# Kernel optimization log

Measured on AMD Instinct MI355X. Metric: run time of the kernel, lower is better.

The kernel has to match this reference:

```python
import jax, jax.numpy as jnp
from jax import lax

D_MODEL = 2048
BATCH = 1
SEQ = 8192
DEPTH = 4

GRID_W = 64
CTX_LEN = 256
N_FG = 4
FG_W = 256
F_WIDTH = N_FG * FG_W
N_HEADS = 16
N_KV_HEADS = 2
HEAD_DIM = 64
Q_GROUP = N_HEADS // N_KV_HEADS
ATT_WIDTH = N_HEADS * HEAD_DIM
KV_WIDTH = N_KV_HEADS * HEAD_DIM
WINDOW = 128
BLOCK = 128
ROPE_BASE = 10000.0
FA_IN = F_WIDTH + ATT_WIDTH + 2 * KV_WIDTH
FA_OUT = F_WIDTH + ATT_WIDTH
D_RNN = D_MODEL
N_RNN_BLOCKS = 8
RNN_BLOCK = D_RNN // N_RNN_BLOCKS
CONV_W = 4
CONV_LEFT = 2
LRU_C = 8.0
D_FF = 5632
FFN_CONV_W = 3
FFN_CONV_LEFT = 1
N_MOD = 6
EPS = 1e-6
NEG_INF = -1e30
N_FA = (DEPTH + 1) // 2
N_RG = DEPTH // 2


def rmsnorm(x, g):
    xf = x.astype(jnp.float32)
    r = lax.rsqrt(jnp.mean(xf * xf, axis=-1, keepdims=True) + EPS)
    return (xf * r).astype(x.dtype) * g


def modulate(h, shift, scale):
    return h * (1 + scale) + shift


def dwconv(x, w, b, left):
    k_w = w.shape[0]
    n = x.shape[1]
    xp = jnp.pad(x, ((0, 0), (left, k_w - 1 - left), (0, 0)))
    y = xp[:, 0:n] * w[0] + b
    for k in range(1, k_w):
        y = y + xp[:, k:k + n] * w[k]
    return y


def _rope_axis(t, pos):
    f = t.shape[-1] // 2
    inv = ROPE_BASE ** (-jnp.arange(f, dtype=jnp.float32) / f)
    ang = pos.astype(jnp.float32)[:, None] * inv[None, :]
    cos = jnp.cos(ang)[:, None, :].astype(t.dtype)
    sin = jnp.sin(ang)[:, None, :].astype(t.dtype)
    t1, t2 = t[..., :f], t[..., f:]
    return jnp.concatenate([t1 * cos - t2 * sin, t1 * sin + t2 * cos], axis=-1)


def rope_2d(t, row_ids, col_ids):
    half = t.shape[-1] // 2
    return jnp.concatenate([_rope_axis(t[..., :half], row_ids), _rope_axis(t[..., half:], col_ids)], axis=-1)


def fourier_mix(u):
    b, n, _ = u.shape
    ug = u.reshape(b, n, N_FG, FG_W).astype(jnp.float32)
    y = jnp.fft.fft2(ug, axes=(1, 3), norm='ortho').real
    return y.reshape(b, n, F_WIDTH).astype(u.dtype)


def _split_fa(u):
    b, n = u.shape[:2]
    f = u[..., :F_WIDTH]
    q = u[..., F_WIDTH:F_WIDTH + ATT_WIDTH].reshape(b, n, N_HEADS, HEAD_DIM)
    k = u[..., F_WIDTH + ATT_WIDTH:F_WIDTH + ATT_WIDTH + KV_WIDTH].reshape(b, n, N_KV_HEADS, HEAD_DIM)
    v = u[..., F_WIDTH + ATT_WIDTH + KV_WIDTH:].reshape(b, n, N_KV_HEADS, HEAD_DIM)
    return f, q, k, v


def _window_mask(nb):
    q_pos = jnp.arange(nb)[:, None, None] * BLOCK + jnp.arange(BLOCK)[None, :, None]
    k_pos = (jnp.arange(nb)[:, None, None] - 1) * BLOCK + jnp.arange(3 * BLOCK)[None, None, :]
    return (jnp.abs(k_pos - q_pos) <= WINDOW) & (k_pos >= 0) & (k_pos < nb * BLOCK)


def _latent_attention(q, k, v, kc, vc, sink):
    b, s = q.shape[:2]
    nb = s // BLOCK
    n_ctx = kc.shape[1]
    qb = (q * HEAD_DIM ** -0.5).reshape(b, nb, BLOCK, N_KV_HEADS, Q_GROUP, HEAD_DIM)

    def bands(t):
        tp = jnp.pad(t, ((0, 0), (BLOCK, BLOCK), (0, 0), (0, 0))).reshape(b, nb + 2, BLOCK, N_KV_HEADS, HEAD_DIM)
        return jnp.concatenate([tp[:, :-2], tp[:, 1:-1], tp[:, 2:]], axis=2)

    kw, vw = bands(k), bands(v)
    s_win = jnp.einsum('bnqkgd,bnskd->bnkgqs', qb, kw).astype(jnp.float32)
    s_win = jnp.where(_window_mask(nb)[None, :, None, None], s_win, NEG_INF)
    s_ctx = jnp.einsum('bnqkgd,bckd->bnkgqc', qb, kc).astype(jnp.float32)
    sink_col = jnp.broadcast_to(sink.astype(jnp.float32).reshape(1, 1, N_KV_HEADS, Q_GROUP, 1, 1), s_win.shape[:-1] + (1,))
    p = jax.nn.softmax(jnp.concatenate([s_win, s_ctx, sink_col], axis=-1), axis=-1)
    p_win = p[..., :3 * BLOCK].astype(v.dtype)
    p_ctx = p[..., 3 * BLOCK:3 * BLOCK + n_ctx].astype(v.dtype)
    o = jnp.einsum('bnkgqs,bnskd->bnqkgd', p_win, vw) + jnp.einsum('bnkgqc,bckd->bnqkgd', p_ctx, vc)
    return o.reshape(b, s, ATT_WIDTH)


def _context_attention(qc, kc, vc, sink):
    b, n_ctx = qc.shape[:2]
    qs = (qc * HEAD_DIM ** -0.5).reshape(b, n_ctx, N_KV_HEADS, Q_GROUP, HEAD_DIM)
    s = jnp.einsum('bqkgd,bckd->bkgqc', qs, kc).astype(jnp.float32)
    sink_col = jnp.broadcast_to(sink.astype(jnp.float32).reshape(1, N_KV_HEADS, Q_GROUP, 1, 1), s.shape[:-1] + (1,))
    p = jax.nn.softmax(jnp.concatenate([s, sink_col], axis=-1), axis=-1)[..., :n_ctx].astype(vc.dtype)
    o = jnp.einsum('bkgqc,bckd->bqkgd', p, vc)
    return o.reshape(b, n_ctx, ATT_WIDTH)


def fourier_attn_mixer(h_lat, h_ctx, w_in, w_out, sink, row_ids, col_ids, ctx_out):
    f, q, k, v = _split_fa(h_lat @ w_in)
    fc, qc, kc, vc = _split_fa(h_ctx @ w_in)
    q = rope_2d(q, row_ids, col_ids)
    k = rope_2d(k, row_ids, col_ids)
    y_lat = jnp.concatenate([fourier_mix(f), _latent_attention(q, k, v, kc, vc, sink)], axis=-1) @ w_out
    y_ctx = None
    if ctx_out:
        y_ctx = jnp.concatenate([fourier_mix(fc), _context_attention(qc, kc, vc, sink)], axis=-1) @ w_out
    return y_lat, y_ctx


def _rglru_gates(xs, w_a, b_a, w_i, b_i, lam):
    b, n = xs.shape[:2]
    xb = xs.reshape(b, n, N_RNN_BLOCKS, RNN_BLOCK)
    r = jax.nn.sigmoid(jnp.einsum('blhi,hij->blhj', xb, w_a.astype(jnp.float32)).reshape(b, n, D_RNN) + b_a.astype(jnp.float32))
    i = jax.nn.sigmoid(jnp.einsum('blhi,hij->blhj', xb, w_i.astype(jnp.float32)).reshape(b, n, D_RNN) + b_i.astype(jnp.float32))
    log_a = -LRU_C * r * jax.nn.softplus(-lam.astype(jnp.float32))
    a = jnp.exp(log_a)
    gx = jnp.sqrt(-jnp.expm1(2.0 * log_a)) * (i * xs)
    return a, gx


def _linear_scan(a, gx, h0, reverse):
    def combine(e1, e2):
        a1, b1 = e1
        a2, b2 = e2
        return a1 * a2, a2 * b1 + b2
    a_cum, b_cum = lax.associative_scan(combine, (a, gx), reverse=reverse, axis=1)
    return b_cum + a_cum * h0[:, None, :]


def rglru_mixer(h_lat, h_ctx, w_in, conv_w, conv_b, w_a, b_a, w_i, b_i, lam, w_out, ctx_out):
    gate, xs = jnp.split(h_lat @ w_in, 2, axis=-1)
    xs_c = h_ctx @ w_in[:, D_RNN:]
    xs = dwconv(xs, conv_w, conv_b, CONV_LEFT).astype(jnp.float32)
    xs_c = dwconv(xs_c, conv_w, conv_b, CONV_LEFT).astype(jnp.float32)
    b = xs_c.shape[0]
    h_dirs, hc_dirs = [], []
    for d, reverse in enumerate((False, True)):
        a, gx = _rglru_gates(xs, w_a[d], b_a[d], w_i[d], b_i[d], lam[d])
        ac, gxc = _rglru_gates(xs_c, w_a[d], b_a[d], w_i[d], b_i[d], lam[d])
        hc = _linear_scan(ac, gxc, jnp.zeros((b, D_RNN), jnp.float32), reverse)
        h0 = hc[:, 0] if reverse else hc[:, -1]
        h_dirs.append(_linear_scan(a, gx, h0, reverse))
        hc_dirs.append(hc)
    y = (h_dirs[0] + h_dirs[1]).astype(h_lat.dtype) * jax.nn.gelu(gate)
    y_lat = y @ w_out
    y_ctx = None
    if ctx_out:
        gate_c = h_ctx @ w_in[:, :D_RNN]
        y_ctx = ((hc_dirs[0] + hc_dirs[1]).astype(h_ctx.dtype) * jax.nn.gelu(gate_c)) @ w_out
    return y_lat, y_ctx


def conv_ffn(h, w_up, conv_w, conv_b, w_down):
    u = dwconv(h @ w_up, conv_w, conv_b, FFN_CONV_LEFT)
    g, v = jnp.split(u, 2, axis=-1)
    return (jax.nn.silu(g) * v) @ w_down


def setup_inputs(seed: int = 0) -> dict:
    key = jax.random.key(seed)
    ks = jax.random.split(key, 32)
    f32 = jnp.float32

    def nrm(k, shape, scale):
        return jax.random.normal(k, shape, f32) * scale

    D = D_MODEL
    u = jax.random.uniform(ks[18], (N_RG, 2, D_RNN), f32, 0.9, 0.999)
    s = u ** (1.0 / LRU_C)
    return {
        'x': nrm(ks[0], (BATCH, SEQ, D), 1.0),
        'c': nrm(ks[1], (BATCH, D), 1.0),
        'ctx': nrm(ks[2], (BATCH, CTX_LEN, D), 1.0),
        'c_ctx': nrm(ks[3], (D,), 1.0),
        'w_mod': nrm(ks[4], (DEPTH, D, N_MOD * D), 0.5 * D ** -0.5),
        'b_mod': nrm(ks[5], (DEPTH, N_MOD * D), 0.02),
        'g_mix': 1.0 + nrm(ks[6], (DEPTH, D), 0.02),
        'g_ffn': 1.0 + nrm(ks[7], (DEPTH, D), 0.02),
        'fa_w_in': nrm(ks[8], (N_FA, D, FA_IN), D ** -0.5),
        'fa_w_out': nrm(ks[9], (N_FA, FA_OUT, D), FA_OUT ** -0.5),
        'attn_sink': nrm(ks[10], (N_FA, N_HEADS), 0.5),
        'rg_w_in': nrm(ks[11], (N_RG, D, 2 * D_RNN), D ** -0.5),
        'rg_conv_w': nrm(ks[12], (N_RG, CONV_W, D_RNN), CONV_W ** -0.5),
        'rg_conv_b': nrm(ks[13], (N_RG, D_RNN), 0.02),
        'rg_w_a': nrm(ks[14], (N_RG, 2, N_RNN_BLOCKS, RNN_BLOCK, RNN_BLOCK), RNN_BLOCK ** -0.5),
        'rg_b_a': nrm(ks[15], (N_RG, 2, D_RNN), 0.02),
        'rg_w_i': nrm(ks[16], (N_RG, 2, N_RNN_BLOCKS, RNN_BLOCK, RNN_BLOCK), RNN_BLOCK ** -0.5),
        'rg_b_i': nrm(ks[17], (N_RG, 2, D_RNN), 0.02),
        'rg_lambda': jnp.log(s) - jnp.log1p(-s),
        'rg_w_out': nrm(ks[19], (N_RG, D_RNN, D), D_RNN ** -0.5),
        'ffn_w_up': nrm(ks[20], (DEPTH, D, 2 * D_FF), D ** -0.5),
        'ffn_conv_w': nrm(ks[21], (DEPTH, FFN_CONV_W, 2 * D_FF), FFN_CONV_W ** -0.5),
        'ffn_conv_b': nrm(ks[22], (DEPTH, 2 * D_FF), 0.02),
        'ffn_w_down': nrm(ks[23], (DEPTH, D_FF, D), D_FF ** -0.5),
        'g_final': 1.0 + nrm(ks[24], (D,), 0.02),
    }


def reference(x, c, ctx, c_ctx, w_mod, b_mod, g_mix, g_ffn, fa_w_in, fa_w_out, attn_sink,
              rg_w_in, rg_conv_w, rg_conv_b, rg_w_a, rg_b_a, rg_w_i, rg_b_i, rg_lambda, rg_w_out,
              ffn_w_up, ffn_conv_w, ffn_conv_b, ffn_w_down, g_final):
    n = x.shape[1]
    rows = n // GRID_W
    row_ids = jnp.repeat(jnp.arange(rows, dtype=jnp.int32), GRID_W)
    col_ids = jnp.tile(jnp.arange(GRID_W, dtype=jnp.int32), rows)
    x_lat, x_ctx = x, ctx
    s_lat = jax.nn.silu(c)
    s_ctx = jax.nn.silu(c_ctx)[None]
    for layer in range(DEPTH):
        ctx_out = layer < DEPTH - 1
        mod_lat = (s_lat @ w_mod[layer] + b_mod[layer])[:, None, :]
        mod_ctx = (s_ctx @ w_mod[layer] + b_mod[layer])[:, None, :]
        sh_m, sc_m, gt_m, sh_f, sc_f, gt_f = jnp.split(mod_lat, N_MOD, axis=-1)
        csh_m, csc_m, cgt_m, csh_f, csc_f, cgt_f = jnp.split(mod_ctx, N_MOD, axis=-1)
        h_lat = modulate(rmsnorm(x_lat, g_mix[layer]), sh_m, sc_m)
        h_ctx = modulate(rmsnorm(x_ctx, g_mix[layer]), csh_m, csc_m)
        i = layer // 2
        if layer % 2 == 0:
            y_lat, y_ctx = fourier_attn_mixer(h_lat, h_ctx, fa_w_in[i], fa_w_out[i], attn_sink[i],
                                              row_ids, col_ids, ctx_out)
        else:
            y_lat, y_ctx = rglru_mixer(h_lat, h_ctx, rg_w_in[i], rg_conv_w[i], rg_conv_b[i], rg_w_a[i], rg_b_a[i],
                                       rg_w_i[i], rg_b_i[i], rg_lambda[i], rg_w_out[i], ctx_out)
        x_lat = x_lat + gt_m * y_lat
        h_lat = modulate(rmsnorm(x_lat, g_ffn[layer]), sh_f, sc_f)
        x_lat = x_lat + gt_f * conv_ffn(h_lat, ffn_w_up[layer], ffn_conv_w[layer], ffn_conv_b[layer], ffn_w_down[layer])
        if ctx_out:
            x_ctx = x_ctx + cgt_m * y_ctx
            h_ctx = modulate(rmsnorm(x_ctx, g_ffn[layer]), csh_f, csc_f)
            x_ctx = x_ctx + cgt_f * conv_ffn(h_ctx, ffn_w_up[layer], ffn_conv_w[layer], ffn_conv_b[layer], ffn_w_down[layer])
    return rmsnorm(x_lat, g_final)
```

## Files before the change

kernel.hip:

```cpp
#include <hip/hip_runtime.h>
#include <cstdio>
#include <cstdint>
#include <cmath>

#ifndef PROBE
#define PROBE 0
#endif
#ifndef MK_ONE_LAUNCH
#define MK_ONE_LAUNCH 1
#endif

namespace pg8 {
#define PG8_LAS __attribute__((address_space(3)))
typedef unsigned short bf16_t;
typedef short bf16x8 __attribute__((ext_vector_type(8)));
typedef float f32x4 __attribute__((ext_vector_type(4)));
typedef unsigned u32x4 __attribute__((ext_vector_type(4)));
typedef unsigned u32x2 __attribute__((ext_vector_type(2)));
constexpr int BM = 256, BK = 64, HALF = 128, HTB = HALF * BK * 2, STAGE_BYTES = 8 * HTB, NXCD = 8, WGM = 4;

__host__ __device__ __forceinline__ int lds_byte(int r, int c) { const int st = (r >> 4) * 2 + (c >> 5), rr = r & 15, cc = c & 31, ob = rr * 64 + cc * 2; return st * 1024 + (ob ^ (((ob >> 9) & 1) << 5)); }
__host__ __device__ __forceinline__ void stage_rc(int b, int& R, int& C) { const int st = b / 1024, sb = b % 1024, swz = sb ^ (((sb >> 9) & 1) << 5); R = (st >> 1) * 16 + swz / 64; C = (st & 1) * 32 + (swz % 64) / 2; }
__host__ __device__ __forceinline__ int perm32(int rho) { const int n = rho >> 4, i = rho & 15; return 8 * (i >> 2) + 4 * n + (i & 3); }

struct Unit { int pm, pn, pb, k0, nt, ks, par; };
struct Gemm { const bf16_t* A; const bf16_t* Bt; int lda, ldb, K; long sA, sB;
    int rmB; long hsB, tsB, tsA; };
__device__ __forceinline__ Gemm mk_gemm(const bf16_t* A, const bf16_t* Bt, int lda, int ldb, int K, long sA, long sB) { Gemm g; g.A = A; g.Bt = Bt; g.lda = lda; g.ldb = ldb; g.K = K; g.sA = sA; g.sB = sB; g.rmB = 1; g.hsB = (long)HALF * ldb * 2; g.tsB = 2 * g.hsB; g.tsA = (long)BM * lda * 2; return g; }

template <bool SPLIT> struct OrderT {
    int nM, nN, nB, nwg, G, c, ntf;
    int nx, xpm, xN, xK, xpb;
    __device__ __forceinline__ void init(int nM_, int nN_, int nB_, int G_, int c_, int K_) { nM = nM_; nN = nN_; nB = nB_; nwg = nM * nN * nB; G = G_; c = c_; ntf = K_ / BK; nx = 0; xpm = 0; xN = 1; xK = 0; xpb = 0; }
    __device__ __forceinline__ void extra(int nslices, int pm_, int nN_, int K_, int pb_ = 0) { nx = nslices * nN_; xpm = pm_; xN = nN_; xK = K_; xpb = pb_; }
    __device__ __forceinline__ bool next(int i, Unit& u) const {
        const long L = (long)i * G + c; if (L >= nwg + (SPLIT ? nx : 0)) return false;
        const bool ex = SPLIT && L >= nwg;
        const int sidx = ex ? (int)L - nwg : 0;
        int wgid = ex ? 0 : (int)L; { const int q = nwg / NXCD, r = nwg % NXCD, xcd = wgid % NXCD, off = wgid / NXCD; wgid = (xcd < r ? xcd * (q + 1) : r * (q + 1) + (xcd - r) * q) + off; }
        const int per = nM * nN; const int pb_ = wgid / per; const int w = wgid % per;
        const int nig = WGM * nN, gid = w / nig, fm = gid * WGM, gsz = (nM - fm) < WGM ? (nM - fm) : WGM;
        const int pm_ = fm + ((w % nig) % gsz), pn_ = (w % nig) / gsz;
        const int xn = SPLIT ? xN : 1;
        u.pm = ex ? xpm : pm_; u.pn = ex ? sidx % xn : pn_; u.pb = ex ? (SPLIT ? xpb : 0) : pb_;
        u.ks = ex ? sidx / xn : -1; u.k0 = ex ? (sidx / xn) * xK : 0; u.nt = ex ? xK / BK : ntf;
        return true;
    }
};
typedef OrderT<false> Order; typedef OrderT<true> OrderSplit;

__device__ __forceinline__ unsigned cvt_pk_bf16(float lo, float hi) { unsigned r; asm volatile("v_cvt_pk_bf16_f32 %0, %1, %2" : "=v"(r) : "v"(lo), "v"(hi)); return r; }

template <class Epi> __device__ __forceinline__ constexpr auto permA_sel(int R, int) -> decltype(Epi::PERMA, int()) { return Epi::PERMA ? ((R & ~63) | ((R & 15) << 2) | ((R >> 4) & 3)) : R; }
template <class Epi> __device__ __forceinline__ constexpr int permA_sel(int R, long) { return R; }
template <class Epi> __device__ __forceinline__ constexpr int permA(int R) { return permA_sel<Epi>(R, 0); }
template <class Epi> __device__ __forceinline__ constexpr auto has_pref(int) -> decltype(Epi::PREFETCH, bool()) { return Epi::PREFETCH; }
template <class Epi> __device__ __forceinline__ constexpr bool has_pref(long) { return false; }
template <class Epi, bool ALIGN_EPI, class Sched>
__device__ __forceinline__ void gemm_phase(PG8_LAS unsigned char* lds, const Gemm g, const Sched& S, const Epi& E, int wv) {
    int lz = 0; asm volatile("" : "+v"(lz)); const int lane = (int)__builtin_amdgcn_mbcnt_hi(~0u, __builtin_amdgcn_mbcnt_lo(~0u, (unsigned)lz)), tid = wv * 64 + lane;
    const int wid = wv, wr = wid >> 2, wc = wid & 3, fr = lane & 15, fq = lane >> 4;
    const __attribute__((address_space(1))) bf16_t* gAg = (const __attribute__((address_space(1))) bf16_t*)g.A; const __attribute__((address_space(1))) bf16_t* gBg = (const __attribute__((address_space(1))) bf16_t*)g.Bt; asm volatile("" : "+s"(gAg), "+s"(gBg));
    const bf16_t* gA = (const bf16_t*)gAg; const bf16_t* gB = (const bf16_t*)gBg;
    unsigned voffA[2], voffB[2];
#pragma unroll
    for (int i = 0; i < 2; ++i) { int R, C; stage_rc(tid * 16 + i * 8192, R, C); const int Rb = Epi::PERM ? ((R & ~31) + perm32(R & 31)) : R;
        const int Ra = permA<Epi>(R); voffA[i] = (unsigned)(Ra * g.lda + C) * 2u; voffB[i] = (unsigned)(Rb * g.rmB * g.ldb + C) * 2u; }
    const size_t kstep = (size_t)(BK * 2);
    const size_t hstepA = (size_t)HALF * g.lda * 2, hstepB = (size_t)g.hsB;
    const unsigned ldsw = (unsigned)wid * 1024u;
    const int aoff = lds_byte(wr * 64 + fr, fq * 8), boff = lds_byte(wc * 32 + fr, fq * 8);
#define PG8_SA(b, h) (((b) * 2 + (h)) * HTB)
#define PG8_SB(b, h) ((4 + (b) * 2 + (h)) * HTB)
#define PG8_STAGE(bufoff, gbase, voff) do { _Pragma("unroll") for (int _i = 0; _i < 2; ++_i) { unsigned _v = (voff)[_i]; asm volatile("" : "+v"(_v));   \
        __builtin_amdgcn_global_load_lds((const unsigned*)((const char*)(gbase) + _v), (PG8_LAS unsigned*)(lds + (bufoff) + ldsw + _i * 8192), 16, 0, 0); } } while (0)
#define PG8_LDA(dst, b, h) do { _Pragma("unroll") for (int m = 0; m < 4; ++m) _Pragma("unroll") for (int k = 0; k < 2; ++k) dst[m][k] = *(const PG8_LAS bf16x8*)(lds + PG8_SA(b, h) + aoff + m * 2048 + k * 1024); } while (0)
#define PG8_LDB(dst, b, h) do { _Pragma("unroll") for (int n = 0; n < 2; ++n) _Pragma("unroll") for (int k = 0; k < 2; ++k) dst[n][k] = *(const PG8_LAS bf16x8*)(lds + PG8_SB(b, h) + boff + n * 2048 + k * 1024); } while (0)
#define PG8_MMA(ai, bj, At, Bt) do { __builtin_amdgcn_s_setprio(1); _Pragma("unroll") for (int m = 0; m < 4; ++m) _Pragma("unroll") for (int n = 0; n < 2; ++n) _Pragma("unroll") for (int k = 0; k < 2; ++k) \
        acc[ai][bj][m][n] = __builtin_amdgcn_mfma_f32_16x16x32_bf16(Bt[n][k], At[m][k], acc[ai][bj][m][n], 0, 0, 0); __builtin_amdgcn_s_setprio(0); } while (0)
#define PG8_WAIT_V(n) asm volatile("s_waitcnt vmcnt(" #n ")" ::: "memory")
#define PG8_WAIT_L(n) asm volatile("s_waitcnt lgkmcnt(" #n ")" ::: "memory")
#define PG8_BAR __builtin_amdgcn_s_barrier()
#define PG8_SCHED __builtin_amdgcn_sched_barrier(0)
    auto PG8_WR = [&]() { int w_ = wr; asm volatile("" : "+s"(w_)); return w_; };
    Unit cur, nxt; int ui = 0;
    if (!S.next(0, cur)) return;
    f32x4 acc[2][2][4][2];
#pragma unroll
    for (int a = 0; a < 2; ++a)
#pragma unroll
        for (int b = 0; b < 2; ++b)
#pragma unroll
            for (int m = 0; m < 4; ++m)
#pragma unroll
                for (int n = 0; n < 2; ++n) acc[a][b][m][n] = (f32x4){0.f, 0.f, 0.f, 0.f};
    bf16x8 At[4][2], B0[2][2], B1[2][2];
    const char* cA = (const char*)(gA + (size_t)cur.pb * g.sA + cur.k0) + (size_t)cur.pm * g.tsA;
    const char* cB = (const char*)(gB + (size_t)cur.pb * g.sB + cur.k0) + (size_t)cur.pn * g.tsB;
    if constexpr (has_pref<Epi>(0)) E.prefetch(cur, 0, wid, lane);
    PG8_STAGE(PG8_SB(0, 0), cB, voffB); PG8_STAGE(PG8_SB(0, 1), cB + hstepB, voffB); PG8_STAGE(PG8_SA(0, 0), cA, voffA); PG8_STAGE(PG8_SA(0, 1), cA + hstepA, voffA);
    if (PG8_WR() == 1) PG8_BAR;
    PG8_WAIT_V(2); PG8_BAR;
    PG8_STAGE(PG8_SB(1, 0), cB + kstep, voffB); PG8_STAGE(PG8_SA(1, 0), cA + kstep, voffA); PG8_STAGE(PG8_SB(1, 1), cB + hstepB + kstep, voffB);
    PG8_WAIT_V(6); PG8_BAR;
    for (;;) {
        const bool has_next = S.next(ui + 1, nxt);
        const char* nA = has_next ? (const char*)(gA + (size_t)nxt.pb * g.sA + nxt.k0) + (size_t)nxt.pm * g.tsA : cA;
        const char* nB = has_next ? (const char*)(gB + (size_t)nxt.pb * g.sB + nxt.k0) + (size_t)nxt.pn * g.tsB : cB;
        int nt = __builtin_amdgcn_readfirstlane(cur.nt); asm volatile("" : "+s"(nt));
        for (int t = 0; t < nt; t += 2) {
            const bool last = (t == nt - 2);
            const char* a1 = cA + (size_t)(t + 1) * kstep;
            const char* a2 = last ? nA : cA + (size_t)(t + 2) * kstep; const char* b2 = last ? nB : cB + (size_t)(t + 2) * kstep;
            const char* a3 = a2 + kstep; const char* b3 = b2 + kstep;
            PG8_LDB(B0, 0, 0); PG8_LDB(B1, 0, 1); PG8_SCHED; PG8_LDA(At, 0, 0); PG8_STAGE(PG8_SA(1, 1), a1 + hstepA, voffA);
            PG8_WAIT_V(8); PG8_WAIT_L(0); PG8_BAR; PG8_MMA(0, 0, At, B0); PG8_MMA(0, 1, At, B1); PG8_BAR; PG8_SCHED;
            PG8_LDA(At, 0, 1); PG8_STAGE(PG8_SB(0, 0), b2, voffB); PG8_STAGE(PG8_SB(0, 1), b2 + hstepB, voffB); PG8_STAGE(PG8_SA(0, 0), a2, voffA);
            PG8_WAIT_V(8); PG8_WAIT_L(0); PG8_BAR; PG8_MMA(1, 0, At, B0); PG8_MMA(1, 1, At, B1); PG8_BAR; PG8_SCHED;
            PG8_LDB(B0, 1, 0); PG8_LDB(B1, 1, 1); PG8_SCHED; PG8_LDA(At, 1, 0); PG8_STAGE(PG8_SA(0, 1), a2 + hstepA, voffA);
            PG8_WAIT_V(8); PG8_WAIT_L(0); PG8_BAR; PG8_MMA(0, 0, At, B0); PG8_MMA(0, 1, At, B1); PG8_BAR; PG8_SCHED;
            PG8_LDA(At, 1, 1); PG8_STAGE(PG8_SB(1, 0), b3, voffB); PG8_STAGE(PG8_SB(1, 1), b3 + hstepB, voffB); PG8_STAGE(PG8_SA(1, 0), a3, voffA);
            PG8_WAIT_V(8); PG8_WAIT_L(0); PG8_BAR; PG8_MMA(1, 0, At, B0); PG8_MMA(1, 1, At, B1); PG8_BAR; PG8_SCHED;
        }
        if constexpr (ALIGN_EPI) { if (PG8_WR() == 0) PG8_BAR; }
        { int fr2 = fr, fq2 = fq; asm volatile("" : "+v"(fr2), "+v"(fq2)); cur.par = ui & 1; E(acc, cur, wr, wc, fr2, fq2); }
        if constexpr (has_pref<Epi>(0)) { if (has_next) E.prefetch(nxt, (ui + 1) & 1, wid, lane); }
        if (!has_next) break;
#pragma unroll
        for (int a = 0; a < 2; ++a)
#pragma unroll
            for (int b = 0; b < 2; ++b)
#pragma unroll
                for (int m = 0; m < 4; ++m)
#pragma unroll
                    for (int n = 0; n < 2; ++n) acc[a][b][m][n] = (f32x4){0.f, 0.f, 0.f, 0.f};
        cur = nxt; cA = nA; cB = nB; ++ui;
        if constexpr (ALIGN_EPI) { if (PG8_WR() == 1) PG8_BAR; }
    }
    PG8_WAIT_V(0);
    if constexpr (!ALIGN_EPI) { if (PG8_WR() == 0) PG8_BAR; }
    PG8_BAR;
#undef PG8_SA
#undef PG8_SB
#undef PG8_STAGE
#undef PG8_LDA
#undef PG8_LDB
#undef PG8_MMA
#undef PG8_WAIT_V
#undef PG8_WAIT_L
#undef PG8_BAR
#undef PG8_SCHED
}
}

constexpr float LOG2E = 1.4426950408889634f;
constexpr int NWAVES = 8, NTHR = NWAVES * 64;
constexpr int D = 2048, SEQ = 8192, CTXL = 256, MT = SEQ + CTXL, DEPTH = 4;
constexpr int FA_IN = 2304, DFF = 5632, DFF2 = 11264, NMOD6 = 6 * D;
constexpr float EPS = 1e-6f;

constexpr size_t MiB = 1u << 20;
constexpr size_t WS_CTL = 0, CTL_ZERO_BYTES = 1 * MiB;
constexpr size_t WS_MODP = 364 * MiB;
constexpr size_t WS_MOD = 4 * MiB;
constexpr size_t WS_ROPE = 5 * MiB;
constexpr size_t WS_SP8 = 5 * MiB + 65536;
constexpr size_t WS_DFTC = 6 * MiB;
constexpr size_t WS_DFTNC = 7 * MiB;
constexpr size_t WS_DA = 7 * MiB + 262144;
constexpr size_t WS_DB4 = 7 * MiB + 393216;
constexpr size_t WS_TW = 7 * MiB + 655360;
constexpr size_t WS_SCAN = 1212 * MiB;
constexpr size_t WS_WGATE = 10 * MiB;
constexpr size_t WS_WINFA = 18 * MiB;
constexpr size_t WS_WOUTFA = 36 * MiB;
constexpr size_t WS_WINRG = 52 * MiB;
constexpr size_t WS_WOUTRG = 84 * MiB;
constexpr size_t WS_WUP = 100 * MiB;
constexpr size_t WS_WDOWN = 276 * MiB;
constexpr size_t WS_DFTN = 364 * MiB;
constexpr size_t WS_X = 620 * MiB;
constexpr size_t WS_H = 686 * MiB;
constexpr size_t WS_TMP = 719 * MiB;
constexpr size_t WS_U = WS_TMP, WS_ACT = 901 * MiB;
constexpr size_t WS_LG = WS_TMP;
constexpr size_t WS_F = WS_TMP, WS_Q = 736 * MiB, WS_KB = 753 * MiB, WS_VB = 756 * MiB, WS_VT = 759 * MiB, WS_VTC = 791 * MiB, WS_ZP = 792 * MiB;
constexpr size_t WS_Z = 992 * MiB;
constexpr size_t WS_GATE = 1025 * MiB;
constexpr size_t WS_XS = 1058 * MiB;
constexpr size_t WS_XSC = 1091 * MiB;
constexpr size_t WS_HF = 1124 * MiB;
constexpr size_t WS_PART = 1190 * MiB;
constexpr size_t WS_PART2 = 1220 * MiB;
constexpr size_t WS_END = 1254 * MiB;
constexpr int CW_BAR = 4096;
constexpr int CW_BGT = 8192, CW_BGM = 8704;

constexpr int RING_BYTES = 131072;
constexpr int MISC_OFF = RING_BYTES + 320, PTAB_OFF = RING_BYTES + 1024, EX_OFF = RING_BYTES + 4096, WB_OFF = RING_BYTES + 12288;
constexpr int LDS_BYTES = 151552;

#define GAS __attribute__((address_space(1)))
#define LAS __attribute__((address_space(3)))
typedef unsigned short bf16;
typedef unsigned v4u __attribute__((ext_vector_type(4)));
typedef unsigned v2u __attribute__((ext_vector_type(2)));
typedef float f32x4 __attribute__((ext_vector_type(4)));
typedef float f32x16 __attribute__((ext_vector_type(16)));
typedef short bf16x8 __attribute__((ext_vector_type(8)));
typedef short s16x4 __attribute__((ext_vector_type(4)));
typedef GAS unsigned gu32;

__device__ __forceinline__ int otid(int wv) { int z = 0; asm volatile("" : "+v"(z)); return wv * 64 + (int)__builtin_amdgcn_mbcnt_hi(~0u, __builtin_amdgcn_mbcnt_lo(~0u, (unsigned)z)); }
__device__ __forceinline__ int obid() { int b = blockIdx.x; asm volatile("" : "+s"(b)); return b; }
__device__ __forceinline__ int ogrid() { int b = gridDim.x; asm volatile("" : "+s"(b)); return b; }
__device__ __forceinline__ bool in_range(int lo, int hi, int k) { asm volatile("" : "+s"(lo), "+s"(hi)); return lo <= k && k < hi; }
__device__ __forceinline__ unsigned f2bf(float f) { unsigned u = __builtin_bit_cast(unsigned, f); return (u + 0x7fffu + ((u >> 16) & 1u)) >> 16; }
__device__ __forceinline__ unsigned pk2(float lo, float hi) { unsigned r; asm("v_cvt_pk_bf16_f32 %0, %1, %2" : "=v"(r) : "v"(lo), "v"(hi)); return r; }
__device__ __forceinline__ float bflo(unsigned w) { return __builtin_bit_cast(float, w << 16); }
__device__ __forceinline__ float bfhi(unsigned w) { return __builtin_bit_cast(float, w & 0xffff0000u); }
__device__ __forceinline__ float bf2f(bf16 h) { return __builtin_bit_cast(float, (unsigned)h << 16); }
__device__ __forceinline__ float lane_xor(float v, int lane, int o) { return __builtin_bit_cast(float, __builtin_amdgcn_ds_bpermute((lane ^ o) << 2, __builtin_bit_cast(int, v))); }
__device__ __forceinline__ float wave_sum(float v, int lane) {
#pragma unroll
    for (int o = 1; o < 64; o <<= 1) v += lane_xor(v, lane, o);
    return v;
}
__device__ __forceinline__ float fexp(float x) { return __builtin_amdgcn_exp2f(x * 1.4426950408889634f); }
__device__ __forceinline__ float frcp(float x) { return __builtin_amdgcn_rcpf(x); }
__device__ __forceinline__ float sigmoidf_(float x) { return frcp(1.0f + fexp(-x)); }
__device__ __forceinline__ float siluf_(float x) { return x * frcp(1.0f + fexp(-x)); }
__device__ __forceinline__ float gelu_tanh(float x) { const float u = 0.7978845608028654f * (x + 0.044715f * x * x * x); return x * frcp(1.0f + fexp(-2.0f * u)); }

#define XB_TMO      128
#define XB_XCNT(j)  (256  + 64 * (j))
#define XB_XSUB(j)  (1280 + 64 * (j))
#define XB_XGEN(j)  (2304 + 64 * (j))
#define XB_TOP      3328
#define XB_TOPGEN   3392
#define XCD_BAR_WORDS 3456
#define XB_SPIN_CAP (1u << 18)
__device__ __forceinline__ unsigned xb_ld(unsigned* p)              { return __hip_atomic_load(p, __ATOMIC_RELAXED, __HIP_MEMORY_SCOPE_AGENT); }
__device__ __forceinline__ unsigned xb_add(unsigned* p, unsigned v) { return __hip_atomic_fetch_add(p, v, __ATOMIC_RELAXED, __HIP_MEMORY_SCOPE_AGENT); }
__device__ __forceinline__ unsigned xb_xcc_id() { return (unsigned)__builtin_amdgcn_s_getreg((3 << 11) | 20) & 0xFu; }
#define XB_SPIN(cond, bar) do { unsigned _sp = 0; while (cond) { __builtin_amdgcn_s_sleep(1); \
    if ((++_sp & 255u) == 0u) { if (xb_ld(&(bar)[XB_TMO])) break; if (_sp > XB_SPIN_CAP) { atomicAdd(&(bar)[XB_TMO], 1u); break; } } } } while (0)
struct XcdBarrier { unsigned* bar; unsigned x; volatile LAS unsigned* st; };
__device__ __forceinline__ XcdBarrier xcd_barrier_post(unsigned* bar, volatile LAS unsigned* st) {
    XcdBarrier b; b.bar = bar; b.x = xb_xcc_id(); b.st = st;
    if (threadIdx.x == 0) (void)xb_add(&bar[XB_XCNT(b.x)], 1u);
    return b;
}
__device__ __forceinline__ void xcd_barrier_complete(unsigned* bar, unsigned x, unsigned& nloc, unsigned& nx) {
    const unsigned G = gridDim.x * gridDim.y * gridDim.z;
    unsigned sum, cnt, mine, sp = 0u;
    for (;;) {
        sum = 0u; cnt = 0u; mine = 0u;
#pragma unroll
        for (unsigned j = 0; j < 16; ++j) { const unsigned c = xb_ld(&bar[XB_XCNT(j)]); sum += c; cnt += (c > 0u) ? 1u : 0u; mine = (j == x) ? c : mine; }
        if (sum == G) break;
        __builtin_amdgcn_s_sleep(1);
        if ((++sp & 255u) == 0u) { if (xb_ld(&bar[XB_TMO])) break; if (sp > XB_SPIN_CAP) { atomicAdd(&bar[XB_TMO], 1u); break; } }
    }
    nloc = mine > 0u ? mine : 1u; nx = cnt > 0u ? cnt : 1u;
}
__device__ __forceinline__ void xcd_barrier(const XcdBarrier& b, int wv) {
    asm volatile("s_waitcnt vmcnt(0)" ::: "memory");
    __syncthreads();
    unsigned bx = b.x; asm volatile("" : "+v"(bx));
    if (otid(wv) == 0) {
        unsigned* bar = b.bar;
        __builtin_amdgcn_s_waitcnt(0);
        unsigned nloc = b.st[0], nx = b.st[1];
        if (nloc == 0u) { xcd_barrier_complete(bar, bx, nloc, nx); b.st[0] = nloc; b.st[1] = nx; }
        const unsigned old = xb_add(&bar[XB_XSUB(bx)], 1u);
        const unsigned gen = old / nloc;
        if (old + 1u == (gen + 1u) * nloc) {
            __builtin_amdgcn_fence(__ATOMIC_RELEASE, "agent");
            asm volatile("s_waitcnt vmcnt(0)" ::: "memory");
            const unsigned og = xb_add(&bar[XB_TOP], 1u);
            const unsigned tg = og / nx;
            if (og + 1u == (tg + 1u) * nx) xb_add(&bar[XB_TOPGEN], 1u);
            else XB_SPIN(xb_ld(&bar[XB_TOPGEN]) == tg, bar);
            __builtin_amdgcn_fence(__ATOMIC_ACQUIRE, "agent");
            xb_add(&bar[XB_XGEN(bx)], 1u);
            asm volatile("s_waitcnt vmcnt(0)" ::: "memory");
        } else {
            XB_SPIN(xb_ld(&bar[XB_XGEN(bx)]) == gen, bar);
            __builtin_amdgcn_fence(__ATOMIC_ACQUIRE, "agent");
            asm volatile("s_waitcnt vmcnt(0)" ::: "memory");
        }
    }
    __syncthreads();
}

using pg8::Unit;
struct EpiStore {
    static constexpr bool PERM = true;
    bf16* O; int ldc; long sC; int split_tiles; long split_stride; float scale;
    __device__ __forceinline__ void operator()(const f32x4 (&acc)[2][2][4][2], const Unit& u, int wr, int wc, int fr, int fq) const {
        const int row0 = u.pm * 256 + wr * 64 + fr; int pn = u.pn; bf16* base = O + (size_t)u.pb * sC;
        if (split_tiles) { const int t = pn / split_tiles; base += (size_t)t * split_stride; pn -= t * split_tiles; }
        const int col0 = pn * 256 + wc * 32 + 8 * fq;
#pragma unroll
        for (int ai = 0; ai < 2; ++ai)
#pragma unroll
            for (int m = 0; m < 4; ++m) { bf16* rowp = base + (size_t)(row0 + ai * 128 + m * 16) * ldc + col0;
#pragma unroll
                for (int bj = 0; bj < 2; ++bj) { const f32x4 v0 = acc[ai][bj][m][0] * scale, v1 = acc[ai][bj][m][1] * scale;
                    v4u w; w.x = pg8::cvt_pk_bf16(v0[0], v0[1]); w.y = pg8::cvt_pk_bf16(v0[2], v0[3]); w.z = pg8::cvt_pk_bf16(v1[0], v1[1]); w.w = pg8::cvt_pk_bf16(v1[2], v1[3]);
                    *(v4u*)(rowp + bj * 128) = w; } }
    }
};
struct EpiRgIn {
    static constexpr bool PERM = true;
    bf16* GATE; bf16* XS; float* PART2;
    __device__ __forceinline__ void operator()(const f32x4 (&acc)[2][2][4][2], const Unit& u, int wr, int wc, int fr, int fq) const {
        if (u.ks >= 0) {
            const int col0 = u.pn * 256 + wc * 32 + 8 * fq;
#pragma unroll
            for (int ai = 0; ai < 2; ++ai)
#pragma unroll
                for (int m = 0; m < 4; ++m) { float* p = PART2 + ((size_t)u.ks * 256 + ai * 128 + wr * 64 + m * 16 + fr) * 4096 + col0;
#pragma unroll
                    for (int bj = 0; bj < 2; ++bj) { *(f32x4*)(p + bj * 128) = acc[ai][bj][m][0]; *(f32x4*)(p + bj * 128 + 4) = acc[ai][bj][m][1]; } }
            return;
        }
        const int row0 = u.pm * 256 + wr * 64 + fr; bf16* base = u.pn < 8 ? GATE : XS; const int col0 = (u.pn & 7) * 256 + wc * 32 + 8 * fq;
#pragma unroll
        for (int ai = 0; ai < 2; ++ai)
#pragma unroll
            for (int m = 0; m < 4; ++m) { bf16* rowp = base + (size_t)(row0 + ai * 128 + m * 16) * D + col0;
#pragma unroll
                for (int bj = 0; bj < 2; ++bj) { const f32x4 v0 = acc[ai][bj][m][0], v1 = acc[ai][bj][m][1];
                    v4u w; w.x = pg8::cvt_pk_bf16(v0[0], v0[1]); w.y = pg8::cvt_pk_bf16(v0[2], v0[3]); w.z = pg8::cvt_pk_bf16(v1[0], v1[1]); w.w = pg8::cvt_pk_bf16(v1[2], v1[3]);
                    *(v4u*)(rowp + bj * 128) = w; } }
    }
};
struct EpiX3 {
    static constexpr bool PERM = true;
    bf16* X3;
    __device__ __forceinline__ void operator()(const f32x4 (&acc)[2][2][4][2], const Unit& u, int wr, int wc, int fr, int fq) const {
#pragma unroll
        for (int ai = 0; ai < 2; ++ai)
#pragma unroll
            for (int m = 0; m < 4; ++m) { const int r = u.pm * 256 + ai * 128 + wr * 64 + m * 16 + fr; const int mch = r >> 1, sgn = r & 1;
#pragma unroll
                for (int bj = 0; bj < 2; ++bj) { const int n2 = 2 * u.pn + bj, n1 = wc * 32 + 8 * fq;
                    bf16* dst = X3 + ((size_t)((u.pb * 256 + mch) * 64 + n2)) * 256 + sgn * 128 + n1;
                    const f32x4 v0 = acc[ai][bj][m][0], v1 = acc[ai][bj][m][1];
                    v4u w; w.x = pg8::cvt_pk_bf16(v0[0], v0[1]); w.y = pg8::cvt_pk_bf16(v0[2], v0[3]); w.z = pg8::cvt_pk_bf16(v1[0], v1[1]); w.w = pg8::cvt_pk_bf16(v1[2], v1[3]);
                    *(v4u*)dst = w; } }
    }
};
struct EpiTw {
    static constexpr bool PERM = true;
    bf16* ZP; const float* twc; const float* tws;
    __device__ __forceinline__ void operator()(const f32x4 (&acc)[2][2][4][2], const Unit& u, int wr, int wc, int fr, int fq) const {
        f32x4 cw[4][2][2], sw[4][2][2];
#pragma unroll
        for (int m = 0; m < 4; ++m) { const int k1 = wr * 64 + m * 16 + fr;
#pragma unroll
            for (int bj = 0; bj < 2; ++bj) { const int n2 = (bj * 128 + wc * 32 + 8 * fq) & 63;
                cw[m][bj][0] = *(const f32x4*)(twc + k1 * 64 + n2); cw[m][bj][1] = *(const f32x4*)(twc + k1 * 64 + n2 + 4);
                sw[m][bj][0] = *(const f32x4*)(tws + k1 * 64 + n2); sw[m][bj][1] = *(const f32x4*)(tws + k1 * 64 + n2 + 4); } }
#pragma unroll
        for (int m = 0; m < 4; ++m) { const int k1 = wr * 64 + m * 16 + fr;
#pragma unroll
            for (int bj = 0; bj < 2; ++bj) { const int colg = u.pn * 256 + bj * 128 + wc * 32 + 8 * fq; const int gm = colg >> 6, n2 = colg & 63;
                bf16* dst = ZP + ((size_t)gm * 128 + k1) * 128 + n2;
                v4u wr_, wi_;
#pragma unroll
                for (int n = 0; n < 2; ++n) { const f32x4 zr = acc[0][bj][m][n], zi = acc[1][bj][m][n], c = cw[m][bj][n], sn = sw[m][bj][n];
                    const f32x4 yr = zr * c + zi * sn, yi = zi * c - zr * sn;
                    if (n == 0) { wr_.x = pg8::cvt_pk_bf16(yr[0], yr[1]); wr_.y = pg8::cvt_pk_bf16(yr[2], yr[3]); wi_.x = pg8::cvt_pk_bf16(yi[0], yi[1]); wi_.y = pg8::cvt_pk_bf16(yi[2], yi[3]); }
                    else { wr_.z = pg8::cvt_pk_bf16(yr[0], yr[1]); wr_.w = pg8::cvt_pk_bf16(yr[2], yr[3]); wi_.z = pg8::cvt_pk_bf16(yi[0], yi[1]); wi_.w = pg8::cvt_pk_bf16(yi[2], yi[3]); } }
                *(v4u*)dst = wr_; *(v4u*)(dst + 64) = wi_; } }
    }
};
struct EpiFftOut {
    static constexpr bool PERM = true;
    bf16* Z; float scale;
    __device__ __forceinline__ void operator()(const f32x4 (&acc)[2][2][4][2], const Unit& u, int wr, int wc, int fr, int fq) const {
        const int col0 = u.pn * 256 + wc * 32 + 8 * fq;
#pragma unroll
        for (int ai = 0; ai < 2; ++ai)
#pragma unroll
            for (int m = 0; m < 4; ++m) { const int tok = 4 * u.pb + 2 * ai + wr + 128 * (16 * m + fr); bf16* rowp = Z + (size_t)tok * D + col0;
#pragma unroll
                for (int bj = 0; bj < 2; ++bj) { const f32x4 v0 = acc[ai][bj][m][0] * scale, v1 = acc[ai][bj][m][1] * scale;
                    v4u w; w.x = pg8::cvt_pk_bf16(v0[0], v0[1]); w.y = pg8::cvt_pk_bf16(v0[2], v0[3]); w.z = pg8::cvt_pk_bf16(v1[0], v1[1]); w.w = pg8::cvt_pk_bf16(v1[2], v1[3]);
                    *(v4u*)(rowp + bj * 128) = w; } }
    }
};
template <int CTRL> __device__ __forceinline__ float dpp_zero(float src) { return __builtin_bit_cast(float, __builtin_amdgcn_update_dpp(0, __builtin_bit_cast(int, src), CTRL, 0xf, 0xf, true)); }
template <int CTRL> __device__ __forceinline__ float dpp_mov(float old, float src) { return __builtin_bit_cast(float, __builtin_amdgcn_update_dpp(__builtin_bit_cast(int, old), __builtin_bit_cast(int, src), CTRL, 0xf, 0xf, false)); }
struct EpiConvAct {
    static constexpr bool PERM = true, PERMA = true, PREFETCH = true;
    bf16* ACT; const float* cw; const float* cb; PG8_LAS float* EX; PG8_LAS float* WB;
    __device__ __forceinline__ void prefetch(const Unit& u, int par, int wid, int lane) const {
        if (wid >= 4) return;
        const int a = wid * 2 + (lane >> 5), piece = lane & 31, isv = a >> 2, k = a & 3;
        const float* src = (k < 3 ? cw + (size_t)k * DFF2 : cb) + isv * DFF + u.pn * 128 + piece * 4;
        __builtin_amdgcn_global_load_lds((const unsigned*)src, (PG8_LAS unsigned*)(WB + par * 1024 + wid * 256), 16, 0, 0);
    }
    __device__ __forceinline__ void operator()(const f32x4 (&acc)[2][2][4][2], const Unit& u, int wr, int wc, int fr, int fq) const {
        const bool ctx = u.ks >= 0;
        const int c0 = u.pn * 128 + wc * 32 + 8 * fq;
        const int grow0 = ctx ? SEQ : 254 * u.pm - 1;
#pragma unroll
        for (int ai = 0; ai < 2; ++ai) { const int blk = ai * 2 + wr;
            const bool first = fr == 0;
            if (fr == 0 || fr == 15) { PG8_LAS float* e = EX + ((blk * 4 + wc) * 2 + (first ? 0 : 1)) * 64 + fq * 16;
#pragma unroll
                for (int bj = 0; bj < 2; ++bj)
#pragma unroll
                    for (int n = 0; n < 2; ++n) { const f32x4 a0 = acc[ai][bj][0][n], a3 = acc[ai][bj][3][n]; f32x4 v;
#pragma unroll
                        for (int i = 0; i < 4; ++i) v[i] = first ? a0[i] : a3[i];
                        *(PG8_LAS f32x4*)(e + bj * 8 + 4 * n) = v; } } }
        asm volatile("s_waitcnt lgkmcnt(0)" ::: "memory"); __builtin_amdgcn_s_barrier(); asm volatile("" ::: "memory");
        if (ctx) conv_body<true>(acc, u.par, wr, wc, fr, fq, c0, grow0, 0, 255, 0, 255);
        else if (u.pm == 0) conv_body<true>(acc, u.par, wr, wc, fr, fq, c0, grow0, 1, 1 << 20, 1, 254);
        else if (u.pm == 32) conv_body<true>(acc, u.par, wr, wc, fr, fq, c0, grow0, -(1 << 20), SEQ - 1 - grow0, 1, SEQ - 1 - grow0);
        else conv_body<false>(acc, u.par, wr, wc, fr, fq, c0, grow0, 0, 0, 1, 254);
    }
    template <bool SP> __device__ __forceinline__ void conv_body(const f32x4 (&acc)[2][2][4][2], int par, int wr, int wc, int fr, int fq, int c0, int grow0, int vlo, int vhi, int slo, int shi) const {
        const f32x4 zero4 = (f32x4){0.f, 0.f, 0.f, 0.f};
#pragma unroll
        for (int ai = 0; ai < 2; ++ai) { const int blk = ai * 2 + wr;
            v2u keep[4];
            const int bp = blk > 0 ? blk - 1 : 0, bn = blk < 3 ? blk + 1 : 3;
            const int tb = blk * 64 + 4 * fr;
            bf16* outp = ACT + ((long)grow0 + tb) * DFF + c0;
#pragma unroll
            for (int n = 0; n < 2; ++n) {
                f32x4 w0[2], w1[2], w2[2], bq[2], up[2], dn[2], a[2][4];
#pragma unroll
                for (int bj = 0; bj < 2; ++bj) { const PG8_LAS float* wl = WB + par * 1024 + bj * 512 + wc * 32 + 8 * fq + 4 * n;
                    w0[bj] = *(const PG8_LAS f32x4*)(wl); w1[bj] = *(const PG8_LAS f32x4*)(wl + 128); w2[bj] = *(const PG8_LAS f32x4*)(wl + 256); bq[bj] = *(const PG8_LAS f32x4*)(wl + 384);
                    const f32x4 pe = *(const PG8_LAS f32x4*)(EX + ((bp * 4 + wc) * 2 + 1) * 64 + fq * 16 + bj * 8 + 4 * n);
                    const f32x4 ne = *(const PG8_LAS f32x4*)(EX + ((bn * 4 + wc) * 2 + 0) * 64 + fq * 16 + bj * 8 + 4 * n);
#pragma unroll
                    for (int mm = 0; mm < 4; ++mm) { a[bj][mm] = acc[ai][bj][mm][n]; if (SP) { if (tb + mm < vlo || tb + mm > vhi) a[bj][mm] = zero4; } }
#pragma unroll
                    for (int i = 0; i < 4; ++i) { up[bj][i] = dpp_mov<0x111>(pe[i], a[bj][3][i]); dn[bj][i] = dpp_mov<0x101>(ne[i], a[bj][0][i]); }
                    if (SP) { if (tb - 1 < vlo || tb - 1 > vhi) up[bj] = zero4; if (tb + 4 < vlo || tb + 4 > vhi) dn[bj] = zero4; } }
#pragma unroll
                for (int m = 0; m < 4; ++m) {
                    const f32x4 gm = m == 0 ? up[0] : a[0][m > 0 ? m - 1 : 0], gp = m == 3 ? dn[0] : a[0][m < 3 ? m + 1 : 3];
                    const f32x4 vm = m == 0 ? up[1] : a[1][m > 0 ? m - 1 : 0], vp = m == 3 ? dn[1] : a[1][m < 3 ? m + 1 : 3];
                    const f32x4 yg = bq[0] + w0[0] * gm + w1[0] * a[0][m] + w2[0] * gp;
                    const f32x4 yv = bq[1] + w0[1] * vm + w1[1] * a[1][m] + w2[1] * vp;
                    const f32x4 t = yg * -1.4426950408889634f; f32x4 e;
#pragma unroll
                    for (int i = 0; i < 4; ++i) e[i] = __builtin_amdgcn_exp2f(t[i]);
                    const f32x4 d = e + 1.0f; f32x4 r;
#pragma unroll
                    for (int i = 0; i < 4; ++i) r[i] = __builtin_amdgcn_rcpf(d[i]);
                    const f32x4 o = (yg * yv) * r;
                    v2u w; w.x = pg8::cvt_pk_bf16(o[0], o[1]); w.y = pg8::cvt_pk_bf16(o[2], o[3]);
                    if (n == 0) keep[m] = w;
                    else if (tb + m >= slo && tb + m <= shi) __builtin_nontemporal_store((v4u){keep[m].x, keep[m].y, w.x, w.y}, (v4u*)(outp + (long)m * DFF)); }
            }
        }
    }
};
struct EpiResid {
    static constexpr bool PERM = true;
    bf16* X; const float* gt_lat; const float* gt_ctx; float* PART; const float* Xin32; const bf16* Xin16;
    __device__ __forceinline__ void operator()(const f32x4 (&acc)[2][2][4][2], const Unit& u, int wr, int wc, int fr, int fq) const {
        const float* gt = (u.pm >= 32) ? gt_ctx : gt_lat;
        const int col0 = u.pn * 256 + wc * 32 + 8 * fq;
        if (u.ks >= 0) {
#pragma unroll
            for (int ai = 0; ai < 2; ++ai)
#pragma unroll
                for (int m = 0; m < 4; ++m) { bf16* p = (bf16*)PART + ((size_t)u.ks * 256 + ai * 128 + wr * 64 + m * 16 + fr) * D + col0;
#pragma unroll
                    for (int bj = 0; bj < 2; ++bj) { const f32x4 a = acc[ai][bj][m][0], b = acc[ai][bj][m][1];
                        *(v4u*)(p + bj * 128) = (v4u){pk2(a[0], a[1]), pk2(a[2], a[3]), pk2(b[0], b[1]), pk2(b[2], b[3])}; } }
            return;
        }
        f32x4 gv[2][2];
#pragma unroll
        for (int bj = 0; bj < 2; ++bj)
#pragma unroll
            for (int n = 0; n < 2; ++n) gv[bj][n] = *(const f32x4*)(gt + col0 + bj * 128 + n * 4);
        if (Xin32) {
#pragma unroll
            for (int ai = 0; ai < 2; ++ai) {
                f32x4 xv[4][2][2];
#pragma unroll
                for (int m = 0; m < 4; ++m) { const float* p = Xin32 + (size_t)(u.pm * 256 + ai * 128 + wr * 64 + m * 16 + fr) * D + col0;
#pragma unroll
                    for (int bj = 0; bj < 2; ++bj)
#pragma unroll
                        for (int n = 0; n < 2; ++n) xv[m][bj][n] = *(const f32x4*)(p + bj * 128 + n * 4); }
#pragma unroll
                for (int m = 0; m < 4; ++m) { bf16* p = X + (size_t)(u.pm * 256 + ai * 128 + wr * 64 + m * 16 + fr) * D + col0;
#pragma unroll
                    for (int bj = 0; bj < 2; ++bj) { const f32x4 a = xv[m][bj][0] + gv[bj][0] * acc[ai][bj][m][0], b = xv[m][bj][1] + gv[bj][1] * acc[ai][bj][m][1];
                        *(v4u*)(p + bj * 128) = (v4u){pk2(a[0], a[1]), pk2(a[2], a[3]), pk2(b[0], b[1]), pk2(b[2], b[3])}; } }
            }
        } else {
#pragma unroll
            for (int ai = 0; ai < 2; ++ai) {
                v4u xv[4][2];
#pragma unroll
                for (int m = 0; m < 4; ++m) { const bf16* p = Xin16 + (size_t)(u.pm * 256 + ai * 128 + wr * 64 + m * 16 + fr) * D + col0;
#pragma unroll
                    for (int bj = 0; bj < 2; ++bj) xv[m][bj] = *(const v4u*)(p + bj * 128); }
#pragma unroll
                for (int m = 0; m < 4; ++m) { bf16* p = X + (size_t)(u.pm * 256 + ai * 128 + wr * 64 + m * 16 + fr) * D + col0;
#pragma unroll
                    for (int bj = 0; bj < 2; ++bj) { const v4u x = xv[m][bj];
                        const f32x4 a = (f32x4){bflo(x.x), bfhi(x.x), bflo(x.y), bfhi(x.y)} + gv[bj][0] * acc[ai][bj][m][0], b = (f32x4){bflo(x.z), bfhi(x.z), bflo(x.w), bfhi(x.w)} + gv[bj][1] * acc[ai][bj][m][1];
                        *(v4u*)(p + bj * 128) = (v4u){pk2(a[0], a[1]), pk2(a[2], a[3]), pk2(b[0], b[1]), pk2(b[2], b[3])}; } }
            }
        }
    }
};
struct EpiRope {
    static constexpr bool PERM = false;
    bf16 *F, *Q, *KB, *VB; const float* ropec; const float* ropes;
    __device__ __forceinline__ void operator()(const f32x4 (&acc)[2][2][4][2], const Unit& u, int wr, int wc, int fr, int fq) const {
        const bool lat = u.pm < 32;
        f32x4 csv[2][4], snv[2][4];
#pragma unroll
        for (int ai = 0; ai < 2; ++ai)
#pragma unroll
            for (int m = 0; m < 4; ++m) {
                const int row = u.pm * 256 + ai * 128 + wr * 64 + m * 16 + fr;
                const int pos = (wc & 1) ? (row & 63) : ((row >> 6) & 127);
                csv[ai][m] = (f32x4){1.f, 1.f, 1.f, 1.f}; snv[ai][m] = (f32x4){0.f, 0.f, 0.f, 0.f};
                if (lat && u.pn >= 4) { csv[ai][m] = *(const f32x4*)(ropec + pos * 16 + 4 * fq); snv[ai][m] = *(const f32x4*)(ropes + pos * 16 + 4 * fq); }
            }
#pragma unroll
        for (int ai = 0; ai < 2; ++ai)
#pragma unroll
            for (int m = 0; m < 4; ++m) {
                const int row = u.pm * 256 + ai * 128 + wr * 64 + m * 16 + fr;
                const f32x4 cs = csv[ai][m], sn = snv[ai][m];
#pragma unroll
                for (int bj = 0; bj < 2; ++bj) {
                    const int c0 = u.pn * 256 + bj * 128 + wc * 32;
                    f32x4 x1 = acc[ai][bj][m][0], x2 = acc[ai][bj][m][1];
                    bf16* dst; int ld;
                    if (c0 < 1024) { dst = F + (size_t)row * 1024 + c0; ld = 0; }
                    else if (c0 < 2048) { dst = Q + (size_t)row * 1024 + (c0 - 1024); ld = 1; }
                    else if (c0 < 2176) { dst = KB + (size_t)row * 128 + (c0 - 2048); ld = 2; }
                    else { dst = VB + (size_t)row * 128 + (c0 - 2176); ld = 3; }
                    if (ld == 1 || ld == 2) {
                        const f32x4 y1 = x1 * cs - x2 * sn, y2 = x1 * sn + x2 * cs;
                        x1 = y1; x2 = y2;
                        if (ld == 1) { x1 = x1 * (0.125f * LOG2E); x2 = x2 * (0.125f * LOG2E); }
                    }
                    v2u w1, w2; w1.x = pg8::cvt_pk_bf16(x1[0], x1[1]); w1.y = pg8::cvt_pk_bf16(x1[2], x1[3]); w2.x = pg8::cvt_pk_bf16(x2[0], x2[1]); w2.y = pg8::cvt_pk_bf16(x2[2], x2[3]);
                    *(v2u*)(dst + 4 * fq) = w1; *(v2u*)(dst + 16 + 4 * fq) = w2;
                }
            }
    }
};
struct EpiGates {
    static constexpr bool PERM = true;
    const float *b_a, *b_i, *lam;
    const bf16* XSC; unsigned* LG;
    __device__ __forceinline__ void operator()(const f32x4 (&acc)[2][2][4][2], const Unit& u, int wr, int wc, int fr, int fq) const {
        const int d = u.pn >> 1, half = u.pn & 1;
        const int col0 = u.pb * 256 + half * 128 + wc * 32 + 8 * fq;
        v2u xwv[2][2][4];
#pragma unroll
        for (int n = 0; n < 2; ++n)
#pragma unroll
            for (int ai = 0; ai < 2; ++ai)
#pragma unroll
                for (int m = 0; m < 4; ++m) xwv[n][ai][m] = *(const v2u*)(XSC + (size_t)(u.pm * 256 + ai * 128 + wr * 64 + m * 16 + fr) * D + col0 + n * 4);
#pragma unroll
        for (int n = 0; n < 2; ++n) {
            const f32x4 ba = *(const f32x4*)(b_a + d * D + col0 + n * 4), bi = *(const f32x4*)(b_i + d * D + col0 + n * 4);
            const f32x4 sp = *(const f32x4*)(lam + d * D + col0 + n * 4) * 1.4426950408889634f;
#pragma unroll
            for (int ai = 0; ai < 2; ++ai)
#pragma unroll
                for (int m = 0; m < 4; ++m) { const int row = u.pm * 256 + ai * 128 + wr * 64 + m * 16 + fr;
                    const v2u xw = xwv[n][ai][m];
                    const f32x4 xs = (f32x4){bflo(xw.x), bfhi(xw.x), bflo(xw.y), bfhi(xw.y)};
                    const f32x4 ta = (acc[ai][0][m][n] + ba) * -1.4426950408889634f, ti = (acc[ai][1][m][n] + bi) * -1.4426950408889634f;
                    f32x4 ea, ei;
#pragma unroll
                    for (int i = 0; i < 4; ++i) { ea[i] = __builtin_amdgcn_exp2f(ta[i]); ei[i] = __builtin_amdgcn_exp2f(ti[i]); }
                    const f32x4 da = ea + 1.0f, di = ei + 1.0f, dd = da * di; f32x4 inv;
#pragma unroll
                    for (int i = 0; i < 4; ++i) inv[i] = __builtin_amdgcn_rcpf(dd[i]);
                    const f32x4 l2 = (di * inv) * sp;
                    f32x4 av;
#pragma unroll
                    for (int i = 0; i < 4; ++i) av[i] = __builtin_amdgcn_exp2f(l2[i]);
                    const f32x4 q = 1.0f - av;
                    const f32x4 om = q * (2.0f - q);
                    f32x4 sq;
#pragma unroll
                    for (int i = 0; i < 4; ++i) sq[i] = __builtin_amdgcn_sqrtf(om[i]);
                    const f32x4 gx = sq * ((da * inv) * xs);
                    v4u lg;
#pragma unroll
                    for (int i = 0; i < 4; ++i) lg[i] = pg8::cvt_pk_bf16(q[i], gx[i]);
                    const size_t o = ((size_t)d * MT + row) * D + col0 + n * 4;
                    *(v4u*)(LG + o) = lg;
                }
        }
    }
};

struct Args { const float* in[25]; float* out; unsigned char* ws; int ph_lo, ph_hi; };
enum { I_X = 0, I_C, I_CTX, I_CCTX, I_WMOD, I_BMOD, I_GMIX, I_GFFN, I_FAWIN, I_FAWOUT, I_SINK, I_RGWIN, I_RGCW, I_RGCB, I_RGWA, I_RGBA, I_RGWI, I_RGBI, I_RGLAM, I_RGWOUT, I_WUP, I_FCW, I_FCB, I_WDOWN, I_GFINAL };

__device__ __forceinline__ const float* inp(LAS unsigned char* lds, int i) {
    unsigned off = PTAB_OFF; asm volatile("" : "+s"(off));
    const volatile LAS unsigned* p = (const volatile LAS unsigned*)(lds + off) + 2 * i;
    const unsigned lo = __builtin_amdgcn_readfirstlane(p[0]), hi = __builtin_amdgcn_readfirstlane(p[1]);
    return (const float*)(GAS const float*)(((unsigned long long)hi << 32) | lo);
}
__device__ __forceinline__ unsigned char* opaque(unsigned char* p) { GAS unsigned char* q = (GAS unsigned char*)p; asm volatile("" : "+s"(q)); return (unsigned char*)q; }
struct TrItem { const float* W; bf16* WT; int ldw, k0, n0, Kdst, drow0, drow1; };
__device__ __forceinline__ void tr_load(const TrItem& d, float (&t)[64], int lane) {
    const float* Wp = d.W + (size_t)d.k0 * d.ldw + d.n0 + lane;
#pragma unroll
    for (int i = 0; i < 64; ++i) t[i] = __builtin_nontemporal_load(Wp + (size_t)i * d.ldw);
}
__device__ __forceinline__ void tr_store(const TrItem& d, const float (&t)[64], LAS unsigned* scr, int lane) {
#pragma unroll
    for (int i = 0; i < 32; ++i) scr[i * 65 + lane] = pk2(t[2 * i], t[2 * i + 1]);
    asm volatile("s_waitcnt lgkmcnt(0)" ::: "memory");
    const int c = lane & 7;
#pragma unroll
    for (int j = 0; j < 8; ++j) { const int n = (lane >> 3) + 8 * j; const LAS unsigned* sp = scr + (4 * c) * 65 + n;
        const v4u o = (v4u){sp[0], sp[65], sp[130], sp[195]};
        const int drow = n < 32 ? d.drow0 + n : d.drow1 + (n - 32);
        *(v4u*)(d.WT + (size_t)drow * d.Kdst + d.k0 + 8 * c) = o; }
    asm volatile("s_waitcnt lgkmcnt(0)" ::: "memory");
}

constexpr int BG0_PRO = 11;
constexpr int NI_FA = 32 * 36 + 32 * 32, NI_RG = 32 * 64 + 32 * 32 + 2 * 2 * 8 * 4 * 4, NI_UP = 32 * 176, NI_DN = 88 * 32, MODKS = 32, NI_MOD = 48 * MODKS;
__device__ __forceinline__ int layer_items(int L) { return ((L & 1) ? NI_RG : NI_FA) + NI_UP + NI_DN; }
__device__ __forceinline__ TrItem layer_item(unsigned char* ws, LAS unsigned char* lds, int L, int r) {
    const int l = L >> 1; TrItem d;
    if ((L & 1) == 0) {
        if (r < 32 * 36) { const int kb = r / 36, nb = r % 36; d = TrItem{inp(lds, I_FAWIN) + (size_t)l * D * FA_IN, (bf16*)(ws + WS_WINFA) + (size_t)l * FA_IN * D, FA_IN, kb * 64, nb * 64, D, nb * 64, nb * 64 + 32}; return d; } r -= 32 * 36;
        if (r < 32 * 32) { const int kb = r / 32, nb = r % 32; d = TrItem{inp(lds, I_FAWOUT) + (size_t)l * D * D, (bf16*)(ws + WS_WOUTFA) + (size_t)l * D * D, D, kb * 64, nb * 64, D, nb * 64, nb * 64 + 32}; return d; } r -= 32 * 32;
    } else {
        if (r < 32 * 64) { const int kb = r / 64, nb = r % 64; d = TrItem{inp(lds, I_RGWIN) + (size_t)l * D * 4096, (bf16*)(ws + WS_WINRG) + (size_t)l * 4096 * D, 4096, kb * 64, nb * 64, D, nb * 64, nb * 64 + 32}; return d; } r -= 32 * 64;
        if (r < 32 * 32) { const int kb = r / 32, nb = r % 32; d = TrItem{inp(lds, I_RGWOUT) + (size_t)l * D * D, (bf16*)(ws + WS_WOUTRG) + (size_t)l * D * D, D, kb * 64, nb * 64, D, nb * 64, nb * 64 + 32}; return d; } r -= 32 * 32;
        if (r < 512) {
            const int nb = r & 3, kb = (r >> 2) & 3, h = (r >> 4) & 7, dd = (r >> 7) & 1, ai = (r >> 8) & 1;
            const int n0 = nb * 64; const int drow = h * 1024 + (dd * 2 + (n0 >> 7)) * 256 + ai * 128 + (n0 & 127);
            d = TrItem{inp(lds, ai ? I_RGWI : I_RGWA) + ((size_t)((l * 2 + dd) * 8 + h)) * 256 * 256, (bf16*)(ws + WS_WGATE) + (size_t)l * 8 * 1024 * 256, 256, kb * 64, n0, 256, drow, drow + 32}; return d; } r -= 512;
    }
    if (r < NI_UP) { const int kb = r / 176, nb = r % 176;
        const int n0 = nb * 64, isv = n0 >= DFF, nn = isv ? n0 - DFF : n0;
        const int dr = (nn >> 7) * 256 + isv * 128 + (nn & 127);
        d = TrItem{inp(lds, I_WUP) + (size_t)L * D * DFF2, (bf16*)(ws + WS_WUP) + (size_t)L * DFF2 * D, DFF2, kb * 64, n0, D, dr, dr + 32}; return d; } r -= NI_UP;
    { const int kb = r / 32, nb = r % 32; d = TrItem{inp(lds, I_WDOWN) + (size_t)L * DFF * D, (bf16*)(ws + WS_WDOWN) + (size_t)L * D * DFF, D, kb * 64, nb * 64, DFF, nb * 64, nb * 64 + 32}; }
    return d;
}
__device__ __forceinline__ void run_layer_items(unsigned char* ws, LAS unsigned char* lds, int L, int it0, int stride, int tot, LAS unsigned* scr, int lane) {
    if (it0 >= tot) return;
    float ta[64], tb[64];
    TrItem da = layer_item(ws, lds, L, it0); tr_load(da, ta, lane);
    for (int it = it0; it < tot; it += stride) {
        const bool more = it + stride < tot; TrItem db = da;
        if (more) { db = layer_item(ws, lds, L, it + stride); tr_load(db, tb, lane); }
        tr_store(da, ta, scr, lane);
        if (more) { da = db;
#pragma unroll
            for (int i = 0; i < 64; ++i) ta[i] = tb[i]; }
    }
}
__device__ __forceinline__ void mod_item(unsigned char* ws, LAS unsigned char* lds, int L, int it, int lane) {
    constexpr int RK = D / MODKS;
    const int ks = it % MODKS, cg = it / MODKS;
    const float* W = inp(lds, I_WMOD) + (size_t)L * D * NMOD6 + (size_t)(ks * RK) * NMOD6 + cg * 256 + lane * 4;
    const float* cl = inp(lds, I_C) + ks * RK; const float* cc = inp(lds, I_CCTX) + ks * RK;
    f32x4 al = (f32x4){0.f, 0.f, 0.f, 0.f}, ac = al;
    for (int k = 0; k < RK; k += 16) {
        f32x4 w[16];
#pragma unroll
        for (int j = 0; j < 16; ++j) w[j] = __builtin_nontemporal_load((const f32x4*)(W + (size_t)(k + j) * NMOD6));
#pragma unroll
        for (int j = 0; j < 16; ++j) { const float s0 = siluf_(cl[k + j]), s1 = siluf_(cc[k + j]); al += w[j] * s0; ac += w[j] * s1; }
    }
    if (ks == 0) { const f32x4 b = *(const f32x4*)(inp(lds, I_BMOD) + (size_t)L * NMOD6 + cg * 256 + lane * 4); al += b; ac += b; }
    float* o = (float*)(ws + WS_MODP) + ((size_t)(ks * 4 + L) * 2) * NMOD6 + cg * 256 + lane * 4;
    *(f32x4*)o = al; *(f32x4*)(o + NMOD6) = ac;
}
__device__ __forceinline__ void mod_final(unsigned char* ws, int L, int bid, int G, int wv) {
    if (L >= DEPTH) return;
    const int tid = otid(wv); const int gtid = bid * NTHR + tid, NGT = G * NTHR;
    const float* part = (const float*)(ws + WS_MODP); float* mod = (float*)(ws + WS_MOD);
    for (int e = gtid; e < 2 * NMOD6; e += NGT) { const int ee = L * 2 * NMOD6 + e; float sacc = 0.f;
#pragma unroll
        for (int ks = 0; ks < MODKS; ++ks) sacc += part[(size_t)ks * 4 * 2 * NMOD6 + ee];
        mod[ee] = sacc; }
}
__device__ __forceinline__ void bg_run(unsigned char* ws, LAS unsigned char* lds, int tgt, int first_idle, int pctA, int pctB, int bid, int G, int wv) {
    if (tgt >= DEPTH) return;
    const int tid = otid(wv), lane = tid & 63;
    LAS unsigned* scr = (LAS unsigned*)(lds + wv * 8448);
    const int tot = layer_items(tgt), nA = (tot * pctA / 100);
    if (bid >= first_idle) {
        const int giw = (bid - first_idle) * NWAVES + wv, nw = (G - first_idle) * NWAVES;
        for (int it = giw; it < NI_MOD; it += nw) mod_item(ws, lds, tgt, it, lane);
        run_layer_items(ws, lds, tgt, (giw + nw - NI_MOD % nw) % nw, nw, nA, scr, lane);
    }
    run_layer_items(ws, lds, tgt, nA + bid * NWAVES + wv, G * NWAVES, tot * pctB / 100, scr, lane);
}
__device__ __forceinline__ void bg_part(unsigned char* ws, LAS unsigned char* lds, int tgt, int nunits, int p0, int p1, int bid, int G, int wv) {
    const int first_idle = nunits - ((nunits - 1) / G) * G;
    if (tgt >= DEPTH || bid < first_idle) return;
    const int tid = otid(wv), lane = tid & 63;
    LAS unsigned* scr = (LAS unsigned*)(lds + wv * 8448);
    const int tot = layer_items(tgt);
    run_layer_items(ws, lds, tgt, tot * p0 / 100 + (bid - first_idle) * NWAVES + wv, (G - first_idle) * NWAVES, tot * p1 / 100, scr, lane);
}

__device__ __forceinline__ void bg_slot(unsigned char* ws, LAS unsigned char* lds, int tgt, int idx, int nidle, bool withmod, int p0, int p1, int wv) {
    if (tgt >= DEPTH || idx < 0) return;
    const int tid = otid(wv), lane = tid & 63;
    LAS unsigned* scr = (LAS unsigned*)(lds + wv * 8448);
    const int giw = idx * NWAVES + wv, nw = nidle * NWAVES; int skew = 0;
    if (withmod) { for (int it = giw; it < NI_MOD; it += nw) mod_item(ws, lds, tgt, it, lane); skew = NI_MOD % nw; }
    const int tot = layer_items(tgt);
    run_layer_items(ws, lds, tgt, tot * p0 / 100 + (giw + nw - skew) % nw, nw, tot * p1 / 100, scr, lane);
}
__device__ __forceinline__ int tail_first(int nunits, int G) { return nunits - ((nunits - 1) / G) * G; }

__device__ __forceinline__ void phase_prologue(unsigned char* ws, LAS unsigned char* lds, int bid, int G, int wv) {
    const int tid = otid(wv), lane = tid & 63, wave = wv; const int gw = bid * NWAVES + wave, NGW = G * NWAVES, gtid = bid * NTHR + tid, NGT = G * NTHR; (void)lane; (void)gw; (void)NGW; (void)gtid; (void)NGT;
    LAS unsigned* scr = (LAS unsigned*)(lds + wave * 8448);
    for (int it = gw; it < NI_MOD; it += NGW) mod_item(ws, lds, 0, it, lane);
    run_layer_items(ws, lds, 0, (gw + NGW - NI_MOD % NGW) % NGW, NGW, layer_items(0) * BG0_PRO / 100, scr, lane);
    {
        bf16* DA = (bf16*)(ws + WS_DA);
        for (int e = gtid; e < 256 * 256; e += NGT) { const int r = e >> 8, cc = e & 255, c = r >> 7, k1 = r & 127, cp = cc >> 7, n1 = cc & 127; const int ph = (k1 * n1) & 127; float sv, cv; sincospif((float)ph * (1.0f / 64.0f), &sv, &cv);
            const float v = (c == 0) ? (cp == 0 ? cv : -sv) : (cp == 0 ? -sv : -cv); DA[e] = (bf16)f2bf(v); }
        bf16* DB = (bf16*)(ws + WS_DB4);
        for (int e = gtid; e < 256 * 512; e += NGT) { const int r = e >> 9, cc = e & 511, pp = r >> 6, k2 = r & 63, p = cc >> 7, c = (cc >> 6) & 1, n2 = cc & 63; const int ph = (k2 * n2) & 63; float sv, cv; sincospif((float)ph * (1.0f / 32.0f), &sv, &cv);
            DB[e] = (bf16)f2bf(p == pp ? (c ? sv : cv) : 0.0f); }
        float* twc = (float*)(ws + WS_TW); float* tws = twc + 128 * 64;
        for (int e = gtid; e < 128 * 64; e += NGT) { const int k1 = e >> 6, n2 = e & 63; float sv, cv; sincospif((float)(k1 * n2) * (1.0f / 4096.0f), &sv, &cv); twc[e] = cv; tws[e] = sv; }
        bf16* C = (bf16*)(ws + WS_DFTC);
        for (int e = gtid; e < 512 * 256; e += NGT) { const int mp = e >> 8, c = e & 255, m = mp >> 1, s = mp & 1; const int ph = (m * c) & 255; float sv, cv; sincospif((float)ph * (1.0f / 128.0f), &sv, &cv); C[e] = (bf16)f2bf(s ? sv : cv); }
        bf16* N = (bf16*)(ws + WS_DFTNC);
        for (int e = gtid; e < 256 * 512; e += NGT) { const int k = e >> 9, cc = e & 511, s = cc >> 8, n = cc & 255; const int ph = (k * n) & 255; float sv, cv; sincospif((float)ph * (1.0f / 128.0f), &sv, &cv); N[e] = (bf16)f2bf(s ? -sv : cv); }
        float* rc = (float*)(ws + WS_ROPE); float* rs = rc + 128 * 16;
        { const float* lam = inp(lds, I_RGLAM); float* sp8 = (float*)(ws + WS_SP8); for (int e = gtid; e < 2 * 2 * D; e += NGT) { const float z = -lam[e]; sp8[e] = -8.0f * (fmaxf(z, 0.f) + log1pf(expf(-fabsf(z)))); } }
        for (int e = gtid; e < 128 * 16; e += NGT) { const int pos = e >> 4, f = e & 15; const float inv = powf(10000.0f, -(float)f / 16.0f); const float ang = (float)pos * inv; rc[e] = cosf(ang); rs[e] = sinf(ang); }
    }
}
__device__ __forceinline__ void phase_norm(const float* XL32, const float* XC32, bf16* X, bf16* H, const float* g, const float* mod_lat, const float* mod_ctx, int ish, int isc, LAS unsigned char* lds, int nrows, const float* PART, int nsl, const float* gtc, int bid, int G, int wv) {
    const int tid = otid(wv), lane = tid & 63, wave = wv; const int gw = bid * NWAVES + wave, NGW = G * NWAVES;
    LAS float* T = (LAS float*)lds;
    for (int i = tid; i < D; i += NTHR) { const float gg = g[i];
        T[i] = gg * (1.0f + mod_lat[isc * D + i]); T[D + i] = mod_lat[ish * D + i]; T[2 * D + i] = gg * (1.0f + mod_ctx[isc * D + i]); T[3 * D + i] = mod_ctx[ish * D + i]; }
    __syncthreads();
    v2u nr[8]; bool have = false;
    if (gw < nrows && !(gw < SEQ ? XL32 != nullptr : XC32 != nullptr)) { const v2u* p = (const v2u*)(X + (size_t)gw * D) + lane;
#pragma unroll
        for (int j = 0; j < 8; ++j) nr[j] = p[64 * j];
        have = true; }
    for (int m = gw; m < nrows; m += NGW) {
        const float* src32 = m < SEQ ? (XL32 ? XL32 + (size_t)m * D : nullptr) : (XC32 ? XC32 + (size_t)(m - SEQ) * D : nullptr);
        v2u* xr = (v2u*)(X + (size_t)m * D) + lane;
        f32x4 v[8]; float s = 0.f;
        if (src32) {
#pragma unroll
            for (int j = 0; j < 8; ++j) v[j] = ((const f32x4*)src32 + lane)[64 * j];
        } else if (have) {
#pragma unroll
            for (int j = 0; j < 8; ++j) { const v2u w = nr[j]; v[j] = (f32x4){bflo(w.x), bfhi(w.x), bflo(w.y), bfhi(w.y)}; }
        } else {
#pragma unroll
            for (int j = 0; j < 8; ++j) { const v2u w = xr[64 * j]; v[j] = (f32x4){bflo(w.x), bfhi(w.x), bflo(w.y), bfhi(w.y)}; }
        }
        { const int mn = m + NGW; have = false;
          if (mn < nrows && !(mn < SEQ ? XL32 != nullptr : XC32 != nullptr)) { const v2u* p = (const v2u*)(X + (size_t)mn * D) + lane;
#pragma unroll
              for (int j = 0; j < 8; ++j) nr[j] = p[64 * j];
              have = true; } }
        if (m >= SEQ && nsl > 0) {
            f32x4 a[8];
#pragma unroll
            for (int j = 0; j < 8; ++j) a[j] = (f32x4){0.f, 0.f, 0.f, 0.f};
            for (int sl = 0; sl < nsl; ++sl) { const v2u* pr = (const v2u*)((const bf16*)PART + ((size_t)sl * 256 + (m - SEQ)) * D) + lane;
#pragma unroll
                for (int j = 0; j < 8; ++j) { const v2u w = pr[64 * j]; a[j] += (f32x4){bflo(w.x), bfhi(w.x), bflo(w.y), bfhi(w.y)}; } }
            const f32x4* g4 = (const f32x4*)gtc + lane;
#pragma unroll
            for (int j = 0; j < 8; ++j) { v[j] += g4[64 * j] * a[j]; v2u w; w.x = pk2(v[j][0], v[j][1]); w.y = pk2(v[j][2], v[j][3]); xr[64 * j] = w;
                v[j] = (f32x4){bflo(w.x), bfhi(w.x), bflo(w.y), bfhi(w.y)}; }
        }
#pragma unroll
        for (int j = 0; j < 8; ++j) s += (v[j][0] * v[j][0] + v[j][1] * v[j][1]) + (v[j][2] * v[j][2] + v[j][3] * v[j][3]);
        const float r = 1.0f / sqrtf(wave_sum(s, lane) * (1.0f / D) + EPS);
        const LAS f32x4* G4 = (const LAS f32x4*)(T + (m >= SEQ ? 2 * D : 0)) + lane; const LAS f32x4* S4 = (const LAS f32x4*)(T + (m >= SEQ ? 3 * D : D)) + lane;
        v2u* o = (v2u*)(H + (size_t)m * D) + lane;
#pragma unroll
        for (int j = 0; j < 8; ++j) { const f32x4 gg = G4[64 * j], ss = S4[64 * j]; const f32x4 h = (v[j] * r) * gg + ss; v2u w; w.x = pk2(h[0], h[1]); w.y = pk2(h[2], h[3]); o[64 * j] = w; }
    }
    __syncthreads();
}
__device__ __forceinline__ void phase_final(const bf16* X, float* out, const float* g, int bid, int G, int wv) {
    const int tid = otid(wv), lane = tid & 63, wave = wv; const int gw = bid * NWAVES + wave, NGW = G * NWAVES, gtid = bid * NTHR + tid, NGT = G * NTHR; (void)lane; (void)gw; (void)NGW; (void)gtid; (void)NGT;
    for (int m = gw; m < SEQ; m += NGW) {
        const v2u* xr = (const v2u*)(X + (size_t)m * D) + lane;
        f32x4 v[8]; float s = 0.f;
#pragma unroll
        for (int j = 0; j < 8; ++j) { const v2u w = xr[64 * j]; v[j] = (f32x4){bflo(w.x), bfhi(w.x), bflo(w.y), bfhi(w.y)}; s += (v[j][0] * v[j][0] + v[j][1] * v[j][1]) + (v[j][2] * v[j][2] + v[j][3] * v[j][3]); }
        const float r = 1.0f / sqrtf(wave_sum(s, lane) * (1.0f / D) + EPS);
        f32x4* o = (f32x4*)(out + (size_t)m * D) + lane; const f32x4* g4 = (const f32x4*)g + lane;
#pragma unroll
        for (int j = 0; j < 8; ++j) o[64 * j] = (v[j] * r) * g4[64 * j];
    }
}
__device__ __forceinline__ void phase_conv4(const bf16* XS, bf16* XSC, bf16* GATE, const float* PART2, const float* cw, const float* cb, int bid, int G, int wv) {
    const int tid = otid(wv), lane = tid & 63, wave = wv; const int gw = bid * NWAVES + wave, NGW = G * NWAVES, gtid = bid * NTHR + tid, NGT = G * NTHR; (void)lane; (void)gw; (void)NGW; (void)gtid; (void)NGT;
    const int cg = gtid & 255, r0 = gtid >> 8, rstep = NGT >> 8;
    float w[4][8], b[8];
#pragma unroll
    for (int i = 0; i < 8; ++i) { b[i] = cb[cg * 8 + i];
#pragma unroll
        for (int k = 0; k < 4; ++k) w[k][i] = cw[k * D + cg * 8 + i]; }
    for (int t = r0; t < MT; t += rstep) {
        const int lo = t < SEQ ? 0 : SEQ, hi = t < SEQ ? SEQ : MT;
        float y[8];
#pragma unroll
        for (int i = 0; i < 8; ++i) y[i] = b[i];
        if (t >= SEQ) {
#pragma unroll
            for (int k = 0; k < 4; ++k) { const int tt = t + k - 2; if (tt >= SEQ && tt < MT) { f32x4 a0 = (f32x4){0.f, 0.f, 0.f, 0.f}, a1 = a0;
#pragma unroll
                    for (int sl = 0; sl < 2; ++sl) { const float* p = PART2 + ((size_t)sl * 256 + (tt - SEQ)) * 4096 + D + cg * 8; a0 += *(const f32x4*)p; a1 += *(const f32x4*)(p + 4); }
#pragma unroll
                    for (int i = 0; i < 4; ++i) { y[i] += w[k][i] * a0[i]; y[4 + i] += w[k][4 + i] * a1[i]; } } }
            f32x4 g0 = (f32x4){0.f, 0.f, 0.f, 0.f}, g1 = g0;
#pragma unroll
            for (int sl = 0; sl < 2; ++sl) { const float* p = PART2 + ((size_t)sl * 256 + (t - SEQ)) * 4096 + cg * 8; g0 += *(const f32x4*)p; g1 += *(const f32x4*)(p + 4); }
            *(v4u*)(GATE + (size_t)t * D + cg * 8) = (v4u){pk2(g0[0], g0[1]), pk2(g0[2], g0[3]), pk2(g1[0], g1[1]), pk2(g1[2], g1[3])};
            *(v4u*)(XSC + (size_t)t * D + cg * 8) = (v4u){pk2(y[0], y[1]), pk2(y[2], y[3]), pk2(y[4], y[5]), pk2(y[6], y[7])};
            continue;
        }
#pragma unroll
        for (int k = 0; k < 4; ++k) { const int tt = t + k - 2; if (tt >= lo && tt < hi) { const v4u x = *(const v4u*)(XS + (size_t)tt * D + cg * 8);
                y[0] += w[k][0] * bflo(x.x); y[1] += w[k][1] * bfhi(x.x); y[2] += w[k][2] * bflo(x.y); y[3] += w[k][3] * bfhi(x.y);
                y[4] += w[k][4] * bflo(x.z); y[5] += w[k][5] * bfhi(x.z); y[6] += w[k][6] * bflo(x.w); y[7] += w[k][7] * bfhi(x.w); } }
        *(v4u*)(XSC + (size_t)t * D + cg * 8) = (v4u){pk2(y[0], y[1]), pk2(y[2], y[3]), pk2(y[4], y[5]), pk2(y[6], y[7])};
    }
}
__device__ __forceinline__ void phase_conv3_ctx(const bf16* U, bf16* ACT, const float* cw, const float* cb, int bid, int G, int wv) {
    const int tid = otid(wv); const int gtid = bid * NTHR + tid, NGT = G * NTHR;
    constexpr int NCG = DFF / 8;
    for (int it = gtid; it < CTXL * NCG; it += NGT) {
        const int cg = it % NCG, t = SEQ + it / NCG, c0 = cg * 8, uc = (c0 >> 7) * 256 + (c0 & 127);
        float yg[8], yv[8];
#pragma unroll
        for (int i = 0; i < 8; ++i) { yg[i] = cb[c0 + i]; yv[i] = cb[DFF + c0 + i]; }
#pragma unroll
        for (int k = 0; k < 3; ++k) { const int tt = t + k - 1; if (tt >= SEQ && tt < MT) {
                const v4u x = *(const v4u*)(U + (size_t)tt * DFF2 + uc); const v4u z = *(const v4u*)(U + (size_t)tt * DFF2 + uc + 128);
                const float xg[8] = {bflo(x.x), bfhi(x.x), bflo(x.y), bfhi(x.y), bflo(x.z), bfhi(x.z), bflo(x.w), bfhi(x.w)}, xv[8] = {bflo(z.x), bfhi(z.x), bflo(z.y), bfhi(z.y), bflo(z.z), bfhi(z.z), bflo(z.w), bfhi(z.w)};
#pragma unroll
                for (int i = 0; i < 8; ++i) { yg[i] += cw[k * DFF2 + c0 + i] * xg[i]; yv[i] += cw[k * DFF2 + DFF + c0 + i] * xv[i]; } } }
        float o[8];
#pragma unroll
        for (int i = 0; i < 8; ++i) o[i] = siluf_(yg[i]) * yv[i];
        *(v4u*)(ACT + (size_t)t * DFF + c0) = (v4u){pk2(o[0], o[1]), pk2(o[2], o[3]), pk2(o[4], o[5]), pk2(o[6], o[7])};
    }
}
constexpr int NSEG = MT / 64;
template <int ST, int NSTEP> __device__ __forceinline__ void scan_col_sum(const LAS unsigned* T, float& h, float& ap) {
#pragma unroll
    for (int j0 = 0; j0 < NSTEP; j0 += 16) { unsigned w[16];
#pragma unroll
        for (int k = 0; k < 16; ++k) w[k] = (j0 + k < NSTEP) ? T[(j0 + k) * ST] : 0u;
#pragma unroll
        for (int k = 0; k < 16; ++k) if (j0 + k < NSTEP) { const float a = 1.0f - bflo(w[k]); h = a * h + bfhi(w[k]); ap *= a; } }
}
template <int ST> __device__ __forceinline__ void scan_col_apply(LAS unsigned* T, float h) {
#pragma unroll
    for (int j0 = 0; j0 < 64; j0 += 16) { unsigned w[16];
#pragma unroll
        for (int k = 0; k < 16; ++k) w[k] = T[(j0 + k) * ST];
#pragma unroll
        for (int k = 0; k < 16; ++k) { h = (1.0f - bflo(w[k])) * h + bfhi(w[k]); w[k] = __builtin_bit_cast(unsigned, h); }
#pragma unroll
        for (int k = 0; k < 16; ++k) T[(j0 + k) * ST] = w[k]; }
}
__device__ __forceinline__ void scan_fetch(v4u (&rg)[8], const unsigned* LG, int item, int tid) {
    const int row0 = (item >> 4) * 64, col0 = (item & 15) * 128;
#pragma unroll
    for (int i = 0; i < 8; ++i) { const int p = tid + i * NTHR, d = p >> 11, r = (p >> 5) & 63, c4 = p & 31; rg[i] = *(const v4u*)(LG + ((size_t)d * MT + row0 + r) * D + col0 + c4 * 4); }
}
__device__ __forceinline__ void scan_stash(LAS unsigned char* lds, const v4u (&rg)[8], int tid) {
#pragma unroll
    for (int i = 0; i < 8; ++i) *(LAS v4u*)(lds + (size_t)(tid + i * NTHR) * 16) = rg[i];
}
template <int NSTEP = 64, bool LOADS = true> __device__ __forceinline__ void phase_scan_sum(LAS unsigned char* lds, const unsigned* LG, float* SUM, int bid, int G, int wv) {
    const int tid = otid(wv);
    v4u rg[8];
    if (LOADS) { if (bid < NSEG * 16) scan_fetch(rg, LG, bid, tid); } else {
#pragma unroll
        for (int i = 0; i < 8; ++i) rg[i] = (v4u){0u, 0u, 0u, 0u}; }
    for (int item = bid; item < NSEG * 16; item += G) {
        const int seg = item >> 4, cg = item & 15;
        scan_stash(lds, rg, tid);
        __syncthreads();
        if (LOADS && item + G < NSEG * 16) scan_fetch(rg, LG, item + G, tid);
        if (tid < 256) { const int d = wv >> 1, col = tid & 127; const LAS unsigned* T = (const LAS unsigned*)lds + col;
            float h = 0.f, ap = 1.f;
            if (d == 0) scan_col_sum<128, NSTEP>(T, h, ap); else scan_col_sum<-128, NSTEP>(T + 8192 + 63 * 128, h, ap);
            float* o = SUM + ((size_t)(d * NSEG + seg) * D + cg * 128 + col) * 2; o[0] = ap; o[1] = h; }
        __syncthreads();
    }
}
__device__ __forceinline__ void phase_scan_carry(const float* SUM, float* HIN, int bid, int G, int wv) {
    const int tid = otid(wv); const int gtid = bid * NTHR + tid, NGT = G * NTHR;
    typedef float f32x2v __attribute__((ext_vector_type(2)));
    for (int it = gtid; it < 2 * D; it += NGT) { const int d = it >> 11, col = it & (D - 1);
        float h = 0.f;
        for (int s0 = 0; s0 < NSEG; s0 += 12) { f32x2v ab[12]; int sg[12];
#pragma unroll
            for (int j = 0; j < 12; ++j) { const int k = s0 + j;
                sg[j] = d == 0 ? (k < 4 ? 128 + k : k - 4) : (k < 4 ? 131 - k : 131 - k);
                ab[j] = *(const f32x2v*)(SUM + ((size_t)(d * NSEG + sg[j]) * D + col) * 2); }
#pragma unroll
            for (int j = 0; j < 12; ++j) { HIN[(size_t)(d * NSEG + sg[j]) * D + col] = h; h = ab[j].x * h + ab[j].y; } }
    }
}
__device__ __forceinline__ void phase_scan_apply(LAS unsigned char* lds, const unsigned* LG, const float* HIN, const bf16* GATE, bf16* Y, int bid, int G, int wv) {
    const int tid = otid(wv);
    v4u rg[8], gtn[2];
    if (bid < NSEG * 16) { scan_fetch(rg, LG, bid, tid);
#pragma unroll
        for (int i = 0; i < 2; ++i) { const int p = tid + i * NTHR, r = p >> 4, c8 = p & 15; gtn[i] = *(const v4u*)(GATE + (size_t)((bid >> 4) * 64 + r) * D + (bid & 15) * 128 + c8 * 8); } }
    for (int item = bid; item < NSEG * 16; item += G) {
        const int seg = item >> 4, cg = item & 15, row0 = seg * 64, col0 = cg * 128;
        scan_stash(lds, rg, tid);
        const v4u gt0 = gtn[0], gt1 = gtn[1];
        __syncthreads();
        if (item + G < NSEG * 16) { const int nx = item + G; scan_fetch(rg, LG, nx, tid);
#pragma unroll
            for (int i = 0; i < 2; ++i) { const int p = tid + i * NTHR, r = p >> 4, c8 = p & 15; gtn[i] = *(const v4u*)(GATE + (size_t)((nx >> 4) * 64 + r) * D + (nx & 15) * 128 + c8 * 8); } }
        if (tid < 256) { const int d = wv >> 1, col = tid & 127; LAS unsigned* T = (LAS unsigned*)lds + col;
            const float h = HIN[(size_t)(d * NSEG + seg) * D + col0 + col];
            if (d == 0) scan_col_apply<128>(T, h); else scan_col_apply<-128>(T + 8192 + 63 * 128, h); }
        __syncthreads();
#pragma unroll
        for (int i = 0; i < 2; ++i) { const int p = tid + i * NTHR, r = p >> 4, c8 = p & 15;
            const LAS f32x4* hf = (const LAS f32x4*)(lds + (size_t)(r * 128 + c8 * 8) * 4); const LAS f32x4* hb = (const LAS f32x4*)(lds + 32768 + (size_t)(r * 128 + c8 * 8) * 4);
            const f32x4 a0 = hf[0] + hb[0], a1 = hf[1] + hb[1]; const v4u g = i == 0 ? gt0 : gt1;
            v4u o; o.x = pk2(a0[0] * gelu_tanh(bflo(g.x)), a0[1] * gelu_tanh(bfhi(g.x))); o.y = pk2(a0[2] * gelu_tanh(bflo(g.y)), a0[3] * gelu_tanh(bfhi(g.y)));
            o.z = pk2(a1[0] * gelu_tanh(bflo(g.z)), a1[1] * gelu_tanh(bfhi(g.z))); o.w = pk2(a1[2] * gelu_tanh(bflo(g.w)), a1[3] * gelu_tanh(bfhi(g.w)));
            *(v4u*)(Y + (size_t)(row0 + r) * D + col0 + c8 * 8) = o; }
        __syncthreads();
    }
}
template <int MODE> __device__ __forceinline__ void phase_attn(LAS unsigned char* lds, const bf16* Q, const bf16* KB, const bf16* VB, bf16* Z, const float* sink, int bid, int G, int wv) {
    constexpr int KRS = 144, BUFB = 64 * KRS;
    const int tid = otid(wv), lane = tid & 63, wid = wv, r32 = lane & 31, hi = lane >> 5;
    LAS unsigned char* Kl = lds; LAS unsigned char* Vl = lds + 2 * BUFB;
    const int skey = tid >> 3, spiece = tid & 7;
    const int nun = (G == 256) ? 1 : (MODE == 0 ? (264 + G - 1) / G : 0);
    for (int ui = 0; ui < nun; ++ui) {
        int unit = bid + ui * G;
        if (G == 256 && MODE == 1) unit = (bid >= 132 && bid < 140) ? 256 + bid - 132 : 264;
        if (unit >= 264) continue;
        const bool isctx = unit >= 256; const int g = unit & 1; const int qb = isctx ? 128 + ((unit - 256) >> 1) : (unit >> 1);
        const int q0 = qb * 64, head = g * 8 + wid; const unsigned soff = (unsigned)(skey * 128 + g * 64 + spiece * 8);
        int c_lo = 0, nwin = 0;
        if (!isctx) { c_lo = qb < 2 ? 2 - qb : 0; const int c_hi = (130 - qb) < 5 ? (130 - qb) : 5; nwin = c_hi - c_lo; }
        const int nch = nwin + 4;
        bf16x8 qf[2][4];
#pragma unroll
        for (int qt = 0; qt < 2; ++qt)
#pragma unroll
            for (int s = 0; s < 4; ++s) qf[qt][s] = *(const bf16x8*)(Q + (size_t)(q0 + qt * 32 + r32) * 1024 + head * 64 + s * 16 + hi * 8);
        float mrun[2] = {-1e20f, -1e20f}, lrun[2] = {0.f, 0.f};
        f32x16 o[2][2];
#pragma unroll
        for (int a = 0; a < 2; ++a)
#pragma unroll
            for (int b = 0; b < 2; ++b)
#pragma unroll
                for (int r = 0; r < 16; ++r) o[a][b][r] = 0.f;
        v4u kvn, vvn;
        {
            const int kr = (0 < nwin) ? q0 - 128 + 64 * c_lo : SEQ;
            const v4u kv = *(const v4u*)(KB + (size_t)__builtin_amdgcn_readfirstlane(kr) * 128 + soff); const v4u vv = *(const v4u*)(VB + (size_t)__builtin_amdgcn_readfirstlane(kr) * 128 + soff);
            const int kr1 = (1 < nwin) ? q0 - 128 + 64 * (c_lo + 1) : SEQ + 64 * (1 - nwin);
            kvn = *(const v4u*)(KB + (size_t)__builtin_amdgcn_readfirstlane(kr1) * 128 + soff); vvn = *(const v4u*)(VB + (size_t)__builtin_amdgcn_readfirstlane(kr1) * 128 + soff);
            *(LAS v4u*)(Kl + skey * KRS + spiece * 16) = kv; *(LAS v4u*)(Vl + skey * KRS + spiece * 16) = vv;
        }
        __syncthreads();
        for (int ci = 0; ci < nch; ++ci) {
            const int buf = ci & 1;
            v4u kv2 = kvn, vv2 = vvn; const bool more = ci + 1 < nch;
            if (ci + 2 < nch) { const int cn = ci + 2; const int kr = (cn < nwin) ? q0 - 128 + 64 * (c_lo + cn) : SEQ + 64 * (cn - nwin);
                kv2 = *(const v4u*)(KB + (size_t)__builtin_amdgcn_readfirstlane(kr) * 128 + soff); vv2 = *(const v4u*)(VB + (size_t)__builtin_amdgcn_readfirstlane(kr) * 128 + soff); }
            const int cw_ = c_lo + ci;
            const bool masked = ci < nwin && (cw_ == 0 || cw_ == 4); const int krow = q0 - 128 + 64 * cw_;
            const LAS unsigned char* Kc = Kl + buf * BUFB; const LAS unsigned char* Vc = Vl + buf * BUFB;
            bf16x8 kf[2][4];
#pragma unroll
            for (int kt = 0; kt < 2; ++kt)
#pragma unroll
                for (int s = 0; s < 4; ++s) kf[kt][s] = *(const LAS bf16x8*)(Kc + (kt * 32 + r32) * KRS + (s * 16 + hi * 8) * 2);
            bf16x8 pf[2][2][2];
#pragma unroll
            for (int qt = 0; qt < 2; ++qt) {
                f32x16 st[2];
#pragma unroll
                for (int kt = 0; kt < 2; ++kt) {
#pragma unroll
                    for (int r = 0; r < 16; ++r) st[kt][r] = 0.f;
#pragma unroll
                    for (int s = 0; s < 4; ++s) st[kt] = __builtin_amdgcn_mfma_f32_32x32x16_bf16(kf[kt][s], qf[qt][s], st[kt], 0, 0, 0); }
                if (masked) {
                    int r32m = r32, him = hi; asm volatile("" : "+v"(r32m), "+v"(him));
                    const int qp = q0 + qt * 32 + r32m;
#pragma unroll
                    for (int kt = 0; kt < 2; ++kt)
#pragma unroll
                        for (int r = 0; r < 16; ++r) { const int dd = krow + kt * 32 + (r & 3) + 8 * (r >> 2) + 4 * him - qp; if (dd > 128 || dd < -128) st[kt][r] = -1e30f; } }
                float mx = fmaxf(st[0][0], st[1][0]);
#pragma unroll
                for (int r = 1; r < 16; ++r) mx = fmaxf(mx, fmaxf(st[0][r], st[1][r]));
                mx = fmaxf(mx, lane_xor(mx, lane, 32));
                if (__builtin_amdgcn_ballot_w64(mx > mrun[qt]) != 0ull) {
                    const float mn = fmaxf(mrun[qt], mx), alpha = exp2f(mrun[qt] - mn); mrun[qt] = mn; lrun[qt] *= alpha;
#pragma unroll
                    for (int dt = 0; dt < 2; ++dt)
#pragma unroll
                        for (int r = 0; r < 16; ++r) o[dt][qt][r] *= alpha; }
                const float mref = mrun[qt]; float ls4[4] = {0.f, 0.f, 0.f, 0.f};
#pragma unroll
                for (int kt = 0; kt < 2; ++kt) {
#pragma unroll
                    for (int r = 0; r < 16; ++r) { const float p = __builtin_amdgcn_exp2f(st[kt][r] - mref); st[kt][r] = p; ls4[r & 3] += p; }
#pragma unroll
                    for (int s2 = 0; s2 < 2; ++s2) { v4u w; w.x = pg8::cvt_pk_bf16(st[kt][8 * s2 + 0], st[kt][8 * s2 + 1]); w.y = pg8::cvt_pk_bf16(st[kt][8 * s2 + 2], st[kt][8 * s2 + 3]);
                        w.z = pg8::cvt_pk_bf16(st[kt][8 * s2 + 4], st[kt][8 * s2 + 5]); w.w = pg8::cvt_pk_bf16(st[kt][8 * s2 + 6], st[kt][8 * s2 + 7]); pf[qt][kt][s2] = __builtin_bit_cast(bf16x8, w); } }
                lrun[qt] += (ls4[0] + ls4[1]) + (ls4[2] + ls4[3]);
            }
            {
                const int i16 = lane & 15, qq = i16 >> 2, pp = i16 & 3;
                const LAS unsigned char* vb = Vc + (4 * hi + qq) * KRS + (16 * ((lane >> 4) & 1) + 4 * pp) * 2;
#pragma unroll
                for (int kt = 0; kt < 2; ++kt) {
                    s16x4 vlo[2][2], vhi[2][2];
#pragma unroll
                    for (int dt = 0; dt < 2; ++dt)
#pragma unroll
                        for (int s2 = 0; s2 < 2; ++s2) { const LAS unsigned char* va = vb + (kt * 32 + 16 * s2) * KRS + dt * 64;
                            vlo[dt][s2] = __builtin_bit_cast(s16x4, __builtin_amdgcn_ds_read_tr16_b64_v4i16((LAS s16x4*)va));
                            vhi[dt][s2] = __builtin_bit_cast(s16x4, __builtin_amdgcn_ds_read_tr16_b64_v4i16((LAS s16x4*)(va + 8 * KRS))); }
#pragma unroll
                    for (int s2 = 0; s2 < 2; ++s2)
#pragma unroll
                        for (int dt = 0; dt < 2; ++dt) { const s16x4 lo = vlo[dt][s2], hi4 = vhi[dt][s2];
                            const bf16x8 vf = (bf16x8){lo[0], lo[1], lo[2], lo[3], hi4[0], hi4[1], hi4[2], hi4[3]};
#pragma unroll
                            for (int qt = 0; qt < 2; ++qt) o[dt][qt] = __builtin_amdgcn_mfma_f32_32x32x16_bf16(vf, pf[qt][kt][s2], o[dt][qt], 0, 0, 0); }
                }
            }
            if (more) { const int nb = buf ^ 1; *(LAS v4u*)(Kl + nb * BUFB + skey * KRS + spiece * 16) = kvn; *(LAS v4u*)(Vl + nb * BUFB + skey * KRS + spiece * 16) = vvn; }
            kvn = kv2; vvn = vv2;
            __syncthreads();
        }
        const float sk = sink[head] * LOG2E;
        int r32z = r32, hiz = hi; asm volatile("" : "+v"(r32z), "+v"(hiz));
#pragma unroll
        for (int qt = 0; qt < 2; ++qt) {
            const float mn = fmaxf(mrun[qt], sk), alpha = exp2f(mrun[qt] - mn);
            float l = lrun[qt]; l += lane_xor(l, lane, 32); l = l * alpha + exp2f(sk - mn);
            const float inv = alpha / l;
            bf16* zr = Z + (size_t)(q0 + qt * 32 + r32z) * D + 1024 + head * 64;
#pragma unroll
            for (int dt = 0; dt < 2; ++dt)
#pragma unroll
                for (int r4 = 0; r4 < 4; ++r4) { v2u w; w.x = pk2(o[dt][qt][4 * r4 + 0] * inv, o[dt][qt][4 * r4 + 1] * inv); w.y = pk2(o[dt][qt][4 * r4 + 2] * inv, o[dt][qt][4 * r4 + 3] * inv);
                    *(v2u*)(zr + dt * 32 + 8 * r4 + 4 * hiz) = w; }
        }
    }
}

constexpr int PH_FINAL = 2 + 16 * DEPTH, PH_END = PH_FINAL + 1;
__global__ void __launch_bounds__(NTHR, 2) fwd_kernel(Args a) {
    extern __shared__ __attribute__((aligned(16))) unsigned char lds_raw[];
    LAS unsigned char* lds = (LAS unsigned char*)lds_raw;
    volatile LAS unsigned* MISC = (volatile LAS unsigned*)(lds + MISC_OFF);
    const int tid = threadIdx.x; const int wv = __builtin_amdgcn_readfirstlane(tid >> 6);
    for (int u = tid; u < (LDS_BYTES - RING_BYTES) / 4; u += NTHR) ((LAS unsigned*)(lds + RING_BYTES))[u] = 0u;
    __syncthreads();
    if (tid < 25) ((LAS unsigned long long*)(lds + PTAB_OFF))[tid] = (unsigned long long)a.in[tid];
    __syncthreads();
    const int lo = a.ph_lo, hi = a.ph_hi;
    XcdBarrier bar; bar.bar = (unsigned*)(a.ws + WS_CTL) + CW_BAR; bar.x = 0; bar.st = nullptr;
    if (hi - lo > 1) bar = xcd_barrier_post((unsigned*)(a.ws + WS_CTL) + CW_BAR, MISC + 8);
#define IN(k) in_range(lo, hi, (k))
#define SEAM(k) do { if (IN(k) && IN((k) + 1)) xcd_barrier(bar, wv); } while (0)
#define BG(frac_num) do { } while (0)
#define WSP unsigned char* ws = opaque(a.ws); const int bid = obid(), G = ogrid(); (void)bid; (void)G

    if (IN(0)) { WSP; phase_prologue(ws, lds, bid, G, wv); __syncthreads(); if (PROBE == 4) { phase_prologue(ws, lds, bid, G, wv); __syncthreads(); } } SEAM(0);
    if (IN(1)) { WSP; mod_final(ws, 0, bid, G, wv); } SEAM(1);

#pragma unroll 1
    for (int L = 0; L < DEPTH; ++L) {
        const int pb = 2 + 16 * L, li = L >> 1;
#define MODL ((const float*)(ws + WS_MOD) + (size_t)(L * 2 + 0) * NMOD6)
#define MODC ((const float*)(ws + WS_MOD) + (size_t)(L * 2 + 1) * NMOD6)
        const bool ctx_out = L < DEPTH - 1;
        if (PROBE == 20 && hi - lo > 1) { for (int rep = 0; rep < 8; ++rep) xcd_barrier(bar, wv); }
        if (IN(pb + 0)) { WSP;
            phase_norm(L == 0 ? inp(lds, I_X) : (const float*)nullptr, L == 0 ? inp(lds, I_CTX) : (const float*)nullptr, (bf16*)(ws + WS_X), (bf16*)(ws + WS_H), inp(lds, I_GMIX) + L * D, MODL, MODC, 0, 1, lds, MT, (const float*)(ws + WS_PART), L > 0 ? 4 : 0, (const float*)(ws + WS_MOD) + (size_t)((L > 0 ? L - 1 : 0) * 2 + 1) * NMOD6 + 5 * D, bid, G, wv); }
        SEAM(pb + 0);
        if ((L & 1) == 0) {
            if (IN(pb + 1)) { WSP;
                pg8::Gemm g = pg8::mk_gemm((const bf16*)(ws + WS_H), (const bf16*)(ws + WS_WINFA) + (size_t)li * FA_IN * D, D, D, D, 0, 0); pg8::Order S; S.init(33, 9, 1, G, bid, g.K);
                EpiRope E{(bf16*)(ws + WS_F), (bf16*)(ws + WS_Q), (bf16*)(ws + WS_KB), (bf16*)(ws + WS_VB), (const float*)(ws + WS_ROPE), (const float*)(ws + WS_ROPE) + 128 * 16};
                pg8::gemm_phase<EpiRope, true>(lds, g, S, E, wv);
                if (PROBE == 6) { __syncthreads(); pg8::gemm_phase<EpiRope, true>(lds, g, S, E, wv); }
                { const int fi = tail_first(297, G); bg_slot(ws, lds, L + 1, bid - fi, G - fi, true, 0, 30, wv); }
            }
            SEAM(pb + 1);
            if (IN(pb + 2)) {
                {   WSP;
                    pg8::Gemm g = pg8::mk_gemm((const bf16*)(ws + WS_DFTC), (const bf16*)(ws + WS_F), 256, 1024, 256, 0, 256); g.rmB = 64; g.hsB = 1024 * 2; g.tsB = 2 * 1024 * 2;
                    pg8::Order S; S.init(2, 32, 4, G, bid, g.K);
                    EpiX3 E{(bf16*)(ws + WS_VT)};
                    pg8::gemm_phase<EpiX3, true>(lds, g, S, E, wv);
                    if (PROBE == 12) { __syncthreads(); pg8::gemm_phase<EpiX3, true>(lds, g, S, E, wv); }
                }
                {   WSP;
                    pg8::Gemm g = pg8::mk_gemm((const bf16*)(ws + WS_DFTC), (const bf16*)(ws + WS_F) + (size_t)SEQ * 1024, 256, 1024, 256, 0, 256); pg8::Order S; S.init(2, 1, 4, G, (bid + G - 16) % G, g.K);
                    EpiStore E{(bf16*)(ws + WS_VTC), 256, (long)512 * 256, 0, 0, 1.0f};
                    pg8::gemm_phase<EpiStore, true>(lds, g, S, E, wv);
                }
                __syncthreads();
                {   WSP;
                    phase_attn<0>(lds, (const bf16*)(ws + WS_Q), (const bf16*)(ws + WS_KB), (const bf16*)(ws + WS_VB), (bf16*)(ws + WS_Z), inp(lds, I_SINK) + li * 16, bid, G, wv);
                    __syncthreads();
                    { const int idx = G == 256 ? (bid < 16 ? bid : (bid >= 24 ? bid - 8 : -1)) : bid, nidle = G == 256 ? 248 : G;
                      bg_slot(ws, lds, L == 0 ? 0 : 3, idx, nidle, false, L == 0 ? BG0_PRO : 30, L == 0 ? 30 : 42, wv); }
                }
            }
            SEAM(pb + 2);
            if (IN(pb + 3)) {
                {   WSP;
                    pg8::Gemm g = pg8::mk_gemm((const bf16*)(ws + WS_DA), (const bf16*)(ws + WS_VT), 256, 256, 256, 0, 0); pg8::Order S; S.init(1, 256, 1, G, bid, g.K);
                    EpiTw E{(bf16*)(ws + WS_ZP), (const float*)(ws + WS_TW), (const float*)(ws + WS_TW) + 128 * 64};
                    pg8::gemm_phase<EpiTw, true>(lds, g, S, E, wv);
                    if (PROBE == 10) { __syncthreads(); pg8::gemm_phase<EpiTw, true>(lds, g, S, E, wv); }
                }
            }
            SEAM(pb + 3);
            if (IN(pb + 4)) { WSP;
                pg8::Gemm g = pg8::mk_gemm((const bf16*)(ws + WS_DB4), (const bf16*)(ws + WS_ZP), 512, 16384, 512, 0, 512); pg8::Order S; S.init(1, 4, 32, G, bid, g.K);
                EpiFftOut E{(bf16*)(ws + WS_Z), 1.0f / 1448.1546878700494f};
                pg8::gemm_phase<EpiFftOut, true>(lds, g, S, E, wv);
                {
                    pg8::Gemm g2 = pg8::mk_gemm((const bf16*)(ws + WS_DFTNC), (const bf16*)(ws + WS_VTC), 512, 512, 512, 0, 0); pg8::Order S2; S2.init(1, 4, 1, G, G >= 256 ? (bid + G - 128) % G : bid, g2.K);
                    EpiStore E2{(bf16*)(ws + WS_Z) + (size_t)SEQ * D, D, 0, 0, 0, 1.0f / 256.0f};
                    pg8::gemm_phase<EpiStore, true>(lds, g2, S2, E2, wv);
                }
                __syncthreads();
                phase_attn<1>(lds, (const bf16*)(ws + WS_Q), (const bf16*)(ws + WS_KB), (const bf16*)(ws + WS_VB), (bf16*)(ws + WS_Z), inp(lds, I_SINK) + li * 16, bid, G, wv);
                __syncthreads();
                { const int fi = tail_first(128, G); bg_slot(ws, lds, L == 0 ? 0 : 3, bid - fi, G - fi, false, L == 0 ? 30 : 42, L == 0 ? 66 : 65, wv); }
            }
            SEAM(pb + 4);
            if (IN(pb + 5)) { WSP;
                pg8::Gemm g = pg8::mk_gemm((const bf16*)(ws + WS_Z), (const bf16*)(ws + WS_WOUTFA) + (size_t)li * D * D, D, D, D, 0, 0); pg8::OrderSplit S; S.init(32, 8, 1, G, bid, g.K); S.extra(4, 32, 8, 512);
                EpiResid E{(bf16*)(ws + WS_X), MODL + 2 * D, MODC + 2 * D, (float*)(ws + WS_PART), L == 0 ? inp(lds, I_X) : (const float*)nullptr, (const bf16*)(ws + WS_X)};
                pg8::gemm_phase<EpiResid, true>(lds, g, S, E, wv);
                { const int fi = tail_first(256 + 32, G); bg_slot(ws, lds, L == 0 ? 0 : 3, bid - fi, G - fi, false, L == 0 ? 66 : 65, L == 0 ? 78 : 73, wv); }
            }
            SEAM(pb + 5);
        } else {
            if (IN(pb + 1)) { WSP;
                pg8::Gemm g = pg8::mk_gemm((const bf16*)(ws + WS_H), (const bf16*)(ws + WS_WINRG) + (size_t)li * 4096 * D, D, D, D, 0, 0); pg8::OrderSplit S; S.init(32, 16, 1, G, bid, g.K); S.extra(2, 32, 16, 1024);
                EpiRgIn E{(bf16*)(ws + WS_GATE), (bf16*)(ws + WS_XS), (float*)(ws + WS_PART2)};
                pg8::gemm_phase<EpiRgIn, true>(lds, g, S, E, wv);
                if (PROBE == 15) { __syncthreads(); pg8::gemm_phase<EpiRgIn, true>(lds, g, S, E, wv); }
                if (L == 1) { const int fi = tail_first(512 + 32, G); bg_slot(ws, lds, 2, bid - fi, G - fi, true, 0, 5, wv); }
            }
            SEAM(pb + 1);
            if (IN(pb + 2)) { WSP; phase_conv4((const bf16*)(ws + WS_XS), (bf16*)(ws + WS_XSC), (bf16*)(ws + WS_GATE), (const float*)(ws + WS_PART2), inp(lds, I_RGCW) + (size_t)li * 4 * D, inp(lds, I_RGCB) + (size_t)li * D, bid, G, wv); }
            SEAM(pb + 2);
            if (IN(pb + 3)) { WSP;
                pg8::Gemm g = pg8::mk_gemm((const bf16*)(ws + WS_XSC), (const bf16*)(ws + WS_WGATE) + (size_t)li * 8 * 1024 * 256, D, 256, 256, 256, (long)1024 * 256); pg8::Order S; S.init(33, 4, 8, G, bid, g.K);
                EpiGates E{inp(lds, I_RGBA) + (size_t)li * 2 * D, inp(lds, I_RGBI) + (size_t)li * 2 * D, (const float*)(ws + WS_SP8) + (size_t)li * 2 * D, (const bf16*)(ws + WS_XSC), (unsigned*)(ws + WS_LG)};
                pg8::gemm_phase<EpiGates, true>(lds, g, S, E, wv);
                if (PROBE == 7) { __syncthreads(); pg8::gemm_phase<EpiGates, true>(lds, g, S, E, wv); }
                if (L == 1) { const int fi = tail_first(33 * 4 * 8, G); bg_slot(ws, lds, 2, bid - fi, G - fi, false, 5, 25, wv); }
            }
            SEAM(pb + 3);
            if (IN(pb + 4)) { WSP; phase_scan_sum(lds, (const unsigned*)(ws + WS_LG), (float*)(ws + WS_SCAN), bid, G, wv); if (PROBE == 8) phase_scan_sum(lds, (const unsigned*)(ws + WS_LG), (float*)(ws + WS_SCAN), bid, G, wv);
                if (PROBE == 13) phase_scan_sum<1, true>(lds, (const unsigned*)(ws + WS_LG), (float*)(ws + WS_HF), bid, G, wv);
                if (PROBE == 14) phase_scan_sum<64, false>(lds, (const unsigned*)(ws + WS_LG), (float*)(ws + WS_HF), bid, G, wv); }
            SEAM(pb + 4);
            if (IN(pb + 5)) { WSP; phase_scan_carry((const float*)(ws + WS_SCAN), (float*)(ws + WS_SCAN + 5 * MiB), bid, G, wv); }
            SEAM(pb + 5);
            if (IN(pb + 6)) { WSP; phase_scan_apply(lds, (const unsigned*)(ws + WS_LG), (const float*)(ws + WS_SCAN + 5 * MiB), (const bf16*)(ws + WS_GATE), (bf16*)(ws + WS_Z), bid, G, wv); if (PROBE == 9) phase_scan_apply(lds, (const unsigned*)(ws + WS_LG), (const float*)(ws + WS_SCAN + 5 * MiB), (const bf16*)(ws + WS_GATE), (bf16*)(ws + WS_Z), bid, G, wv); }
            SEAM(pb + 6);
            if (IN(pb + 7)) { WSP;
                pg8::Gemm g = pg8::mk_gemm((const bf16*)(ws + WS_Z), (const bf16*)(ws + WS_WOUTRG) + (size_t)li * D * D, D, D, D, 0, 0); pg8::OrderSplit S; S.init(32, 8, 1, G, bid, g.K); if (ctx_out) S.extra(4, 32, 8, 512);
                EpiResid E{(bf16*)(ws + WS_X), MODL + 2 * D, MODC + 2 * D, (float*)(ws + WS_PART), (const float*)nullptr, (const bf16*)(ws + WS_X)};
                pg8::gemm_phase<EpiResid, true>(lds, g, S, E, wv);
                if (L == 1) { const int fi = tail_first(256 + 32, G); bg_slot(ws, lds, 2, bid - fi, G - fi, false, 25, 37, wv); }
            }
            SEAM(pb + 7);
        }
        if (IN(pb + 8)) { WSP;
            phase_norm((const float*)nullptr, L == 0 ? inp(lds, I_CTX) : (const float*)nullptr, (bf16*)(ws + WS_X), (bf16*)(ws + WS_H), inp(lds, I_GFFN) + L * D, MODL, MODC, 3, 4, lds, ctx_out ? MT : SEQ, (const float*)(ws + WS_PART), 4, MODC + 2 * D, bid, G, wv);
            if (PROBE == 3) phase_norm((const float*)nullptr, (const float*)nullptr, (bf16*)(ws + WS_X), (bf16*)(ws + WS_H), inp(lds, I_GFFN) + L * D, MODL, MODC, 3, 4, lds, ctx_out ? MT : SEQ, (const float*)(ws + WS_PART), 0, MODC + 2 * D, bid, G, wv); }
        SEAM(pb + 8);
        if (IN(pb + 9)) { WSP;
            pg8::Gemm g = pg8::mk_gemm((const bf16*)(ws + WS_H) - D, (const bf16*)(ws + WS_WUP) + (size_t)L * DFF2 * D, D, D, D, (long)(SEQ + 1) * D, 0); g.tsA = (long)254 * D * 2;
            pg8::OrderSplit S; S.init(33, 44, 1, G, bid, g.K); if (ctx_out) S.extra(1, 0, 44, D, 1);
            EpiConvAct E{(bf16*)(ws + WS_ACT), inp(lds, I_FCW) + (size_t)L * 3 * DFF2, inp(lds, I_FCB) + (size_t)L * DFF2, (LAS float*)(lds + EX_OFF), (LAS float*)(lds + WB_OFF)};
            pg8::gemm_phase<EpiConvAct, true>(lds, g, S, E, wv);
            if (PROBE == 1) { __syncthreads(); pg8::gemm_phase<EpiConvAct, true>(lds, g, S, E, wv); }
            if (ctx_out) { const int fi = tail_first(33 * 44 + 44, G); bg_slot(ws, lds, L == 0 ? 0 : L + 1, bid - fi, G - fi, false, L == 0 ? 78 : (L == 1 ? 37 : 73), L == 0 ? 100 : (L == 1 ? 55 : 85), wv); }
            mod_final(ws, L + 1, bid, G, wv);
        }
        SEAM(pb + 9);
        if (IN(pb + 11)) { WSP;
            pg8::Gemm g = pg8::mk_gemm((const bf16*)(ws + WS_ACT), (const bf16*)(ws + WS_WDOWN) + (size_t)L * D * DFF, DFF, DFF, DFF, 0, 0); pg8::OrderSplit S; S.init(32, 8, 1, G, bid, g.K); if (ctx_out) S.extra(4, 32, 8, 1408);
            EpiResid E{(bf16*)(ws + WS_X), MODL + 5 * D, MODC + 5 * D, (float*)(ws + WS_PART), (const float*)nullptr, (const bf16*)(ws + WS_X)};
            pg8::gemm_phase<EpiResid, true>(lds, g, S, E, wv);
            if (ctx_out) { const int fi = tail_first(256 + 32, G); bg_slot(ws, lds, L + 1, bid - fi, G - fi, false, L == 0 ? 30 : (L == 1 ? 55 : 85), 100, wv); }
            if (PROBE == 16) { __syncthreads(); EpiResid E0{(bf16*)(ws + WS_X), (const float*)(ws + 524288), (const float*)(ws + 524288), (float*)(ws + WS_PART), (const float*)nullptr, (const bf16*)(ws + WS_X)}; pg8::gemm_phase<EpiResid, true>(lds, g, S, E0, wv); }
        }
        SEAM(pb + 11);
    }
    if (IN(PH_FINAL)) { WSP; phase_final((const bf16*)(ws + WS_X), a.out, inp(lds, I_GFINAL), bid, G, wv); }
#undef IN
#undef SEAM
#undef WSP
#undef MODL
#undef MODC
}

extern "C" void kernel_launch(void* const* d_in, const int* in_sizes, int n_in, void* d_out, int out_size, void* d_ws, size_t ws_size, hipStream_t stream) {
    static int grid = 0;
    if (grid == 0) {
        if (n_in != 25 || out_size != SEQ * D || ws_size < WS_END) { fprintf(stderr, "kernel_launch: unexpected shapes (n_in %d out %d ws %zu)\n", n_in, out_size, ws_size); grid = -1; return; }
        int dev = 0, cus = 0, per_cu = 0;
        if (hipGetDevice(&dev) != hipSuccess || hipDeviceGetAttribute(&cus, hipDeviceAttributeMultiprocessorCount, dev) != hipSuccess) { grid = -1; return; }
        if (hipFuncSetAttribute((const void*)fwd_kernel, hipFuncAttributeMaxDynamicSharedMemorySize, LDS_BYTES) != hipSuccess) { fprintf(stderr, "kernel_launch: hipFuncSetAttribute failed\n"); grid = -1; return; }
        if (hipOccupancyMaxActiveBlocksPerMultiprocessor(&per_cu, (const void*)fwd_kernel, NTHR, LDS_BYTES) != hipSuccess || per_cu < 1) fprintf(stderr, "kernel_launch: occupancy query says %d\n", per_cu);
        (void)hipGetLastError();
        grid = cus;
    }
    if (grid < 0) return;
    (void)hipMemsetAsync((char*)d_ws + WS_CTL, 0, CTL_ZERO_BYTES, stream);
    Args a{};
    for (int i = 0; i < 25; ++i) a.in[i] = (const float*)d_in[i];
    a.out = (float*)d_out; a.ws = (unsigned char*)d_ws;
#if MK_ONE_LAUNCH
    a.ph_lo = 0; a.ph_hi = PH_END;
    hipLaunchKernelGGL(fwd_kernel, dim3(grid), dim3(NTHR), LDS_BYTES, stream, a);
#else
    for (int p = 0; p < PH_END; ++p) {
        if (p >= 2 && p < PH_FINAL) { const int L = (p - 2) >> 4, k = (p - 2) & 15; const bool fa = (L & 1) == 0;
            const bool used = fa ? (k <= 5 || (k >= 8 && k <= 11)) : (k <= 7 || (k >= 8 && k <= 11)); if (!used) continue; }
        a.ph_lo = p; a.ph_hi = p + 1;
        hipLaunchKernelGGL(fwd_kernel, dim3(grid), dim3(NTHR), LDS_BYTES, stream, a);
    }
#endif
}
```

Baseline: 3.889 ms.

## Batch loads in norm/final/conv4 phases, parallelize scan carry, fold sink into softmax

Bundles many independent tweaks. The norm, final-norm and partial-sum loops now issue several rows' loads before computing, and the scan carry becomes a two-level parallel scan through LDS. The depthwise conv4 reuses a 19-row register window across 16 output rows. Attention seeds the running max with the sink logit and subtracts it inside the MFMA accumulator init, using v_max3 for the reductions. Background-slot work percentages are rebalanced and one slot is dropped. The nontemporal store becomes a plain store and gate bias loads are hoisted. These aim to raise memory-level parallelism and trim serial work, at the cost of more register pressure and a risk of changed numerics in the attention rescale.

Result: faster. 3.753 ms (-3.5%).

```diff
diff --git a/kernel.hip b/kernel.hip
--- a/kernel.hip
+++ b/kernel.hip
@@ -221,6 +221,7 @@
 __device__ __forceinline__ float bfhi(unsigned w) { return __builtin_bit_cast(float, w & 0xffff0000u); }
 __device__ __forceinline__ float bf2f(bf16 h) { return __builtin_bit_cast(float, (unsigned)h << 16); }
 __device__ __forceinline__ float lane_xor(float v, int lane, int o) { return __builtin_bit_cast(float, __builtin_amdgcn_ds_bpermute((lane ^ o) << 2, __builtin_bit_cast(int, v))); }
+__device__ __forceinline__ float max3_(float a, float b, float c) { float d; asm("v_max3_f32 %0, %1, %2, %3" : "=v"(d) : "v"(a), "v"(b), "v"(c)); return d; }
 __device__ __forceinline__ float wave_sum(float v, int lane) {
 #pragma unroll
     for (int o = 1; o < 64; o <<= 1) v += lane_xor(v, lane, o);
@@ -461,7 +462,7 @@
                     const f32x4 o = (yg * yv) * r;
                     v2u w; w.x = pg8::cvt_pk_bf16(o[0], o[1]); w.y = pg8::cvt_pk_bf16(o[2], o[3]);
                     if (n == 0) keep[m] = w;
-                    else if (tb + m >= slo && tb + m <= shi) __builtin_nontemporal_store((v4u){keep[m].x, keep[m].y, w.x, w.y}, (v4u*)(outp + (long)m * DFF)); }
+                    else if (tb + m >= slo && tb + m <= shi) *(v4u*)(outp + (long)m * DFF) = (v4u){keep[m].x, keep[m].y, w.x, w.y}; }
             }
         }
     }
@@ -576,10 +577,13 @@
             for (int ai = 0; ai < 2; ++ai)
 #pragma unroll
                 for (int m = 0; m < 4; ++m) xwv[n][ai][m] = *(const v2u*)(XSC + (size_t)(u.pm * 256 + ai * 128 + wr * 64 + m * 16 + fr) * D + col0 + n * 4);
+        f32x4 bav[2], biv[2], spv[2];
+#pragma unroll
+        for (int n = 0; n < 2; ++n) { bav[n] = *(const f32x4*)(b_a + d * D + col0 + n * 4); biv[n] = *(const f32x4*)(b_i + d * D + col0 + n * 4); spv[n] = *(const f32x4*)(lam + d * D + col0 + n * 4); }
 #pragma unroll
         for (int n = 0; n < 2; ++n) {
-            const f32x4 ba = *(const f32x4*)(b_a + d * D + col0 + n * 4), bi = *(const f32x4*)(b_i + d * D + col0 + n * 4);
-            const f32x4 sp = *(const f32x4*)(lam + d * D + col0 + n * 4) * 1.4426950408889634f;
+            const f32x4 ba = bav[n], bi = biv[n];
+            const f32x4 sp = spv[n] * 1.4426950408889634f;
 #pragma unroll
             for (int ai = 0; ai < 2; ++ai)
 #pragma unroll
@@ -642,7 +646,7 @@
     asm volatile("s_waitcnt lgkmcnt(0)" ::: "memory");
 }
 
-constexpr int BG0_PRO = 11;
+constexpr int BG0_PRO = 30;
 constexpr int NI_FA = 32 * 36 + 32 * 32, NI_RG = 32 * 64 + 32 * 32 + 2 * 2 * 8 * 4 * 4, NI_UP = 32 * 176, NI_DN = 88 * 32, MODKS = 32, NI_MOD = 48 * MODKS;
 __device__ __forceinline__ int layer_items(int L) { return ((L & 1) ? NI_RG : NI_FA) + NI_UP + NI_DN; }
 __device__ __forceinline__ TrItem layer_item(unsigned char* ws, LAS unsigned char* lds, int L, int r) {
@@ -762,14 +766,16 @@
 __device__ __forceinline__ void phase_norm(const float* XL32, const float* XC32, bf16* X, bf16* H, const float* g, const float* mod_lat, const float* mod_ctx, int ish, int isc, LAS unsigned char* lds, int nrows, const float* PART, int nsl, const float* gtc, int bid, int G, int wv) {
     const int tid = otid(wv), lane = tid & 63, wave = wv; const int gw = bid * NWAVES + wave, NGW = G * NWAVES;
     LAS float* T = (LAS float*)lds;
-    for (int i = tid; i < D; i += NTHR) { const float gg = g[i];
-        T[i] = gg * (1.0f + mod_lat[isc * D + i]); T[D + i] = mod_lat[ish * D + i]; T[2 * D + i] = gg * (1.0f + mod_ctx[isc * D + i]); T[3 * D + i] = mod_ctx[ish * D + i]; }
-    __syncthreads();
     v2u nr[8]; bool have = false;
     if (gw < nrows && !(gw < SEQ ? XL32 != nullptr : XC32 != nullptr)) { const v2u* p = (const v2u*)(X + (size_t)gw * D) + lane;
 #pragma unroll
         for (int j = 0; j < 8; ++j) nr[j] = p[64 * j];
         have = true; }
+    {   static_assert(D == 4 * NTHR, "one f32x4 of each table vector per thread");
+        const int i4 = tid * 4;
+        const f32x4 gg = *(const f32x4*)(g + i4), lsc = *(const f32x4*)(mod_lat + isc * D + i4), lsh = *(const f32x4*)(mod_lat + ish * D + i4), csc = *(const f32x4*)(mod_ctx + isc * D + i4), csh = *(const f32x4*)(mod_ctx + ish * D + i4);
+        *(LAS f32x4*)(T + i4) = gg * (lsc + 1.0f); *(LAS f32x4*)(T + D + i4) = lsh; *(LAS f32x4*)(T + 2 * D + i4) = gg * (csc + 1.0f); *(LAS f32x4*)(T + 3 * D + i4) = csh; }
+    __syncthreads();
     for (int m = gw; m < nrows; m += NGW) {
         const float* src32 = m < SEQ ? (XL32 ? XL32 + (size_t)m * D : nullptr) : (XC32 ? XC32 + (size_t)(m - SEQ) * D : nullptr);
         v2u* xr = (v2u*)(X + (size_t)m * D) + lane;
@@ -793,9 +799,16 @@
             f32x4 a[8];
 #pragma unroll
             for (int j = 0; j < 8; ++j) a[j] = (f32x4){0.f, 0.f, 0.f, 0.f};
-            for (int sl = 0; sl < nsl; ++sl) { const v2u* pr = (const v2u*)((const bf16*)PART + ((size_t)sl * 256 + (m - SEQ)) * D) + lane;
-#pragma unroll
-                for (int j = 0; j < 8; ++j) { const v2u w = pr[64 * j]; a[j] += (f32x4){bflo(w.x), bfhi(w.x), bflo(w.y), bfhi(w.y)}; } }
+            for (int s0 = 0; s0 < nsl; s0 += 4) {
+                v2u pw[4][8];
+#pragma unroll
+                for (int q = 0; q < 4; ++q) { const v2u* pr = (const v2u*)((const bf16*)PART + ((size_t)(s0 + q) * 256 + (m - SEQ)) * D) + lane;
+#pragma unroll
+                    for (int j = 0; j < 8; ++j) { pw[q][j] = (v2u){0u, 0u}; if (s0 + q < nsl) pw[q][j] = pr[64 * j]; } }
+#pragma unroll
+                for (int q = 0; q < 4; ++q)
+#pragma unroll
+                    for (int j = 0; j < 8; ++j) { const v2u w = pw[q][j]; a[j] += (f32x4){bflo(w.x), bfhi(w.x), bflo(w.y), bfhi(w.y)}; } }
             const f32x4* g4 = (const f32x4*)gtc + lane;
 #pragma unroll
             for (int j = 0; j < 8; ++j) { v[j] += g4[64 * j] * a[j]; v2u w; w.x = pk2(v[j][0], v[j][1]); w.y = pk2(v[j][2], v[j][3]); xr[64 * j] = w;
@@ -813,15 +826,26 @@
 }
 __device__ __forceinline__ void phase_final(const bf16* X, float* out, const float* g, int bid, int G, int wv) {
     const int tid = otid(wv), lane = tid & 63, wave = wv; const int gw = bid * NWAVES + wave, NGW = G * NWAVES, gtid = bid * NTHR + tid, NGT = G * NTHR; (void)lane; (void)gw; (void)NGW; (void)gtid; (void)NGT;
-    for (int m = gw; m < SEQ; m += NGW) {
-        const v2u* xr = (const v2u*)(X + (size_t)m * D) + lane;
-        f32x4 v[8]; float s = 0.f;
-#pragma unroll
-        for (int j = 0; j < 8; ++j) { const v2u w = xr[64 * j]; v[j] = (f32x4){bflo(w.x), bfhi(w.x), bflo(w.y), bfhi(w.y)}; s += (v[j][0] * v[j][0] + v[j][1] * v[j][1]) + (v[j][2] * v[j][2] + v[j][3] * v[j][3]); }
-        const float r = 1.0f / sqrtf(wave_sum(s, lane) * (1.0f / D) + EPS);
-        f32x4* o = (f32x4*)(out + (size_t)m * D) + lane; const f32x4* g4 = (const f32x4*)g + lane;
-#pragma unroll
-        for (int j = 0; j < 8; ++j) o[64 * j] = (v[j] * r) * g4[64 * j];
+    for (int m0 = gw; m0 < SEQ; m0 += 4 * NGW) {
+        v2u xw[4][8];
+#pragma unroll
+        for (int q = 0; q < 4; ++q) { const int m = m0 + q * NGW;
+#pragma unroll
+            for (int j = 0; j < 8; ++j) xw[q][j] = (v2u){0u, 0u};
+            if (m < SEQ) { const v2u* xr = (const v2u*)(X + (size_t)m * D) + lane;
+#pragma unroll
+                for (int j = 0; j < 8; ++j) xw[q][j] = xr[64 * j]; } }
+#pragma unroll
+        for (int q = 0; q < 4; ++q) { const int m = m0 + q * NGW;
+            if (m < SEQ) {
+                f32x4 v[8]; float s = 0.f;
+#pragma unroll
+                for (int j = 0; j < 8; ++j) { const v2u w = xw[q][j]; v[j] = (f32x4){bflo(w.x), bfhi(w.x), bflo(w.y), bfhi(w.y)}; s += (v[j][0] * v[j][0] + v[j][1] * v[j][1]) + (v[j][2] * v[j][2] + v[j][3] * v[j][3]); }
+                const float r = 1.0f / sqrtf(wave_sum(s, lane) * (1.0f / D) + EPS);
+                f32x4* o = (f32x4*)(out + (size_t)m * D) + lane; const f32x4* g4 = (const f32x4*)g + lane;
+#pragma unroll
+                for (int j = 0; j < 8; ++j) o[64 * j] = (v[j] * r) * g4[64 * j];
+            } }
     }
 }
 __device__ __forceinline__ void phase_conv4(const bf16* XS, bf16* XSC, bf16* GATE, const float* PART2, const float* cw, const float* cb, int bid, int G, int wv) {
@@ -832,12 +856,32 @@
     for (int i = 0; i < 8; ++i) { b[i] = cb[cg * 8 + i];
 #pragma unroll
         for (int k = 0; k < 4; ++k) w[k][i] = cw[k * D + cg * 8 + i]; }
-    for (int t = r0; t < MT; t += rstep) {
-        const int lo = t < SEQ ? 0 : SEQ, hi = t < SEQ ? SEQ : MT;
+    {
+        const int c16 = gtid >> 8;
+        for (int ch = c16; ch < SEQ / 16; ch += rstep) {
+            int t0 = ch * 16; asm volatile("" : "+v"(t0));
+            v4u x[19];
+#pragma unroll
+            for (int j = 0; j < 19; ++j) { const int tt = t0 + j - 2; x[j] = (v4u){0u, 0u, 0u, 0u}; if (tt >= 0 && tt < SEQ) x[j] = *(const v4u*)(XS + (unsigned)(tt * D + cg * 8)); }
+#pragma unroll
+            for (int r = 0; r < 16; ++r) {
+                float y[8];
+#pragma unroll
+                for (int i = 0; i < 8; ++i) y[i] = b[i];
+#pragma unroll
+                for (int k = 0; k < 4; ++k) { const v4u xx = x[r + k];
+                    y[0] += w[k][0] * bflo(xx.x); y[1] += w[k][1] * bfhi(xx.x); y[2] += w[k][2] * bflo(xx.y); y[3] += w[k][3] * bfhi(xx.y);
+                    y[4] += w[k][4] * bflo(xx.z); y[5] += w[k][5] * bfhi(xx.z); y[6] += w[k][6] * bflo(xx.w); y[7] += w[k][7] * bfhi(xx.w); }
+                *(v4u*)(XSC + (unsigned)((t0 + r) * D + cg * 8)) = (v4u){pk2(y[0], y[1]), pk2(y[2], y[3]), pk2(y[4], y[5]), pk2(y[6], y[7])};
+            }
+        }
+    }
+    for (int it = gtid; it < CTXL * 256; it += NGT) {
+        const int t = SEQ + (it >> 8);
         float y[8];
 #pragma unroll
         for (int i = 0; i < 8; ++i) y[i] = b[i];
-        if (t >= SEQ) {
+        {
 #pragma unroll
             for (int k = 0; k < 4; ++k) { const int tt = t + k - 2; if (tt >= SEQ && tt < MT) { f32x4 a0 = (f32x4){0.f, 0.f, 0.f, 0.f}, a1 = a0;
 #pragma unroll
@@ -849,13 +893,7 @@
             for (int sl = 0; sl < 2; ++sl) { const float* p = PART2 + ((size_t)sl * 256 + (t - SEQ)) * 4096 + cg * 8; g0 += *(const f32x4*)p; g1 += *(const f32x4*)(p + 4); }
             *(v4u*)(GATE + (size_t)t * D + cg * 8) = (v4u){pk2(g0[0], g0[1]), pk2(g0[2], g0[3]), pk2(g1[0], g1[1]), pk2(g1[2], g1[3])};
             *(v4u*)(XSC + (size_t)t * D + cg * 8) = (v4u){pk2(y[0], y[1]), pk2(y[2], y[3]), pk2(y[4], y[5]), pk2(y[6], y[7])};
-            continue;
-        }
-#pragma unroll
-        for (int k = 0; k < 4; ++k) { const int tt = t + k - 2; if (tt >= lo && tt < hi) { const v4u x = *(const v4u*)(XS + (size_t)tt * D + cg * 8);
-                y[0] += w[k][0] * bflo(x.x); y[1] += w[k][1] * bfhi(x.x); y[2] += w[k][2] * bflo(x.y); y[3] += w[k][3] * bfhi(x.y);
-                y[4] += w[k][4] * bflo(x.z); y[5] += w[k][5] * bfhi(x.z); y[6] += w[k][6] * bflo(x.w); y[7] += w[k][7] * bfhi(x.w); } }
-        *(v4u*)(XSC + (size_t)t * D + cg * 8) = (v4u){pk2(y[0], y[1]), pk2(y[2], y[3]), pk2(y[4], y[5]), pk2(y[6], y[7])};
+        }
     }
 }
 __device__ __forceinline__ void phase_conv3_ctx(const bf16* U, bf16* ACT, const float* cw, const float* cb, int bid, int G, int wv) {
@@ -924,18 +962,25 @@
         __syncthreads();
     }
 }
-__device__ __forceinline__ void phase_scan_carry(const float* SUM, float* HIN, int bid, int G, int wv) {
-    const int tid = otid(wv); const int gtid = bid * NTHR + tid, NGT = G * NTHR;
-    typedef float f32x2v __attribute__((ext_vector_type(2)));
-    for (int it = gtid; it < 2 * D; it += NGT) { const int d = it >> 11, col = it & (D - 1);
+__device__ __forceinline__ void phase_scan_carry(LAS unsigned char* lds, const float* SUM, float* HIN, int bid, int G, int wv) {
+    const int tid = otid(wv); typedef float f32x2v __attribute__((ext_vector_type(2)));
+    LAS float* MA = (LAS float*)lds; LAS float* MB = MA + 512;
+    for (int cb = bid; cb < 32; cb += G) {
+        const int ci = cb * 128 + (tid & 127), p = tid >> 7, d = ci >> 11, col = ci & (D - 1);
+        f32x2v ab[33];
+#pragma unroll
+        for (int j = 0; j < 33; ++j) { const int k = p * 33 + j; const int sg = d == 0 ? (k < 4 ? 128 + k : k - 4) : 131 - k; ab[j] = *(const f32x2v*)(SUM + ((size_t)(d * NSEG + sg) * D + col) * 2); }
+        float A = 1.f, B = 0.f;
+#pragma unroll
+        for (int j = 0; j < 33; ++j) { A = ab[j].x * A; B = ab[j].x * B + ab[j].y; }
+        MA[p * 128 + (tid & 127)] = A; MB[p * 128 + (tid & 127)] = B;
+        __syncthreads();
         float h = 0.f;
-        for (int s0 = 0; s0 < NSEG; s0 += 12) { f32x2v ab[12]; int sg[12];
-#pragma unroll
-            for (int j = 0; j < 12; ++j) { const int k = s0 + j;
-                sg[j] = d == 0 ? (k < 4 ? 128 + k : k - 4) : (k < 4 ? 131 - k : 131 - k);
-                ab[j] = *(const f32x2v*)(SUM + ((size_t)(d * NSEG + sg[j]) * D + col) * 2); }
-#pragma unroll
-            for (int j = 0; j < 12; ++j) { HIN[(size_t)(d * NSEG + sg[j]) * D + col] = h; h = ab[j].x * h + ab[j].y; } }
+#pragma unroll
+        for (int q = 0; q < 3; ++q) if (q < p) h = MA[q * 128 + (tid & 127)] * h + MB[q * 128 + (tid & 127)];
+#pragma unroll
+        for (int j = 0; j < 33; ++j) { const int k = p * 33 + j; const int sg = d == 0 ? (k < 4 ? 128 + k : k - 4) : 131 - k; HIN[(size_t)(d * NSEG + sg) * D + col] = h; h = ab[j].x * h + ab[j].y; }
+        __syncthreads();
     }
 }
 __device__ __forceinline__ void phase_scan_apply(LAS unsigned char* lds, const unsigned* LG, const float* HIN, const bf16* GATE, bf16* Y, int bid, int G, int wv) {
@@ -944,16 +989,19 @@
     if (bid < NSEG * 16) { scan_fetch(rg, LG, bid, tid);
 #pragma unroll
         for (int i = 0; i < 2; ++i) { const int p = tid + i * NTHR, r = p >> 4, c8 = p & 15; gtn[i] = *(const v4u*)(GATE + (size_t)((bid >> 4) * 64 + r) * D + (bid & 15) * 128 + c8 * 8); } }
+    const int hd = (wv >> 1) & 1, hcol = tid & 127; float hn = 0.f;
+    if (bid < NSEG * 16) hn = HIN[(size_t)(hd * NSEG + (bid >> 4)) * D + (bid & 15) * 128 + hcol];
     for (int item = bid; item < NSEG * 16; item += G) {
         const int seg = item >> 4, cg = item & 15, row0 = seg * 64, col0 = cg * 128;
         scan_stash(lds, rg, tid);
-        const v4u gt0 = gtn[0], gt1 = gtn[1];
+        const v4u gt0 = gtn[0], gt1 = gtn[1]; const float hcur = hn;
         __syncthreads();
         if (item + G < NSEG * 16) { const int nx = item + G; scan_fetch(rg, LG, nx, tid);
 #pragma unroll
-            for (int i = 0; i < 2; ++i) { const int p = tid + i * NTHR, r = p >> 4, c8 = p & 15; gtn[i] = *(const v4u*)(GATE + (size_t)((nx >> 4) * 64 + r) * D + (nx & 15) * 128 + c8 * 8); } }
+            for (int i = 0; i < 2; ++i) { const int p = tid + i * NTHR, r = p >> 4, c8 = p & 15; gtn[i] = *(const v4u*)(GATE + (size_t)((nx >> 4) * 64 + r) * D + (nx & 15) * 128 + c8 * 8); }
+            hn = HIN[(size_t)(hd * NSEG + (nx >> 4)) * D + (nx & 15) * 128 + hcol]; }
         if (tid < 256) { const int d = wv >> 1, col = tid & 127; LAS unsigned* T = (LAS unsigned*)lds + col;
-            const float h = HIN[(size_t)(d * NSEG + seg) * D + col0 + col];
+            const float h = hcur;
             if (d == 0) scan_col_apply<128>(T, h); else scan_col_apply<-128>(T + 8192 + 63 * 128, h); }
         __syncthreads();
 #pragma unroll
@@ -986,7 +1034,8 @@
         for (int qt = 0; qt < 2; ++qt)
 #pragma unroll
             for (int s = 0; s < 4; ++s) qf[qt][s] = *(const bf16x8*)(Q + (size_t)(q0 + qt * 32 + r32) * 1024 + head * 64 + s * 16 + hi * 8);
-        float mrun[2] = {-1e20f, -1e20f}, lrun[2] = {0.f, 0.f};
+        const float sk = sink[head] * LOG2E;
+        float mrun[2] = {sk, sk}, lrun[2] = {hi == 0 ? 1.0f : 0.0f, hi == 0 ? 1.0f : 0.0f};
         f32x16 o[2][2];
 #pragma unroll
         for (int a = 0; a < 2; ++a)
@@ -1023,7 +1072,7 @@
 #pragma unroll
                 for (int kt = 0; kt < 2; ++kt) {
 #pragma unroll
-                    for (int r = 0; r < 16; ++r) st[kt][r] = 0.f;
+                    for (int r = 0; r < 16; ++r) st[kt][r] = -mrun[qt];
 #pragma unroll
                     for (int s = 0; s < 4; ++s) st[kt] = __builtin_amdgcn_mfma_f32_32x32x16_bf16(kf[kt][s], qf[qt][s], st[kt], 0, 0, 0); }
                 if (masked) {
@@ -1033,21 +1082,25 @@
                     for (int kt = 0; kt < 2; ++kt)
 #pragma unroll
                         for (int r = 0; r < 16; ++r) { const int dd = krow + kt * 32 + (r & 3) + 8 * (r >> 2) + 4 * him - qp; if (dd > 128 || dd < -128) st[kt][r] = -1e30f; } }
-                float mx = fmaxf(st[0][0], st[1][0]);
-#pragma unroll
-                for (int r = 1; r < 16; ++r) mx = fmaxf(mx, fmaxf(st[0][r], st[1][r]));
-                mx = fmaxf(mx, lane_xor(mx, lane, 32));
-                if (__builtin_amdgcn_ballot_w64(mx > mrun[qt]) != 0ull) {
-                    const float mn = fmaxf(mrun[qt], mx), alpha = exp2f(mrun[qt] - mn); mrun[qt] = mn; lrun[qt] *= alpha;
+                float mx = max3_(st[0][0], st[1][0], st[0][1]);
+#pragma unroll
+                for (int r = 1; r < 15; ++r) mx = max3_(mx, st[1][r], st[0][r + 1]);
+                { const float ml = st[1][15]; mx = max3_(mx, ml, ml); const float mo = lane_xor(mx, lane, 32); mx = max3_(mx, mo, mo); }
+                if (__builtin_amdgcn_ballot_w64(mx > 0.0f) != 0ull) {
+                    const float mn = fmaxf(mx, 0.0f), alpha = __builtin_amdgcn_exp2f(-mn); mrun[qt] += mn; lrun[qt] *= alpha;
 #pragma unroll
                     for (int dt = 0; dt < 2; ++dt)
 #pragma unroll
-                        for (int r = 0; r < 16; ++r) o[dt][qt][r] *= alpha; }
-                const float mref = mrun[qt]; float ls4[4] = {0.f, 0.f, 0.f, 0.f};
+                        for (int r = 0; r < 16; ++r) o[dt][qt][r] *= alpha;
+#pragma unroll
+                    for (int kt = 0; kt < 2; ++kt)
+#pragma unroll
+                        for (int r = 0; r < 16; ++r) st[kt][r] -= mn; }
+                float ls4[4] = {0.f, 0.f, 0.f, 0.f};
 #pragma unroll
                 for (int kt = 0; kt < 2; ++kt) {
 #pragma unroll
-                    for (int r = 0; r < 16; ++r) { const float p = __builtin_amdgcn_exp2f(st[kt][r] - mref); st[kt][r] = p; ls4[r & 3] += p; }
+                    for (int r = 0; r < 16; ++r) { const float p = __builtin_amdgcn_exp2f(st[kt][r]); st[kt][r] = p; ls4[r & 3] += p; }
 #pragma unroll
                     for (int s2 = 0; s2 < 2; ++s2) { v4u w; w.x = pg8::cvt_pk_bf16(st[kt][8 * s2 + 0], st[kt][8 * s2 + 1]); w.y = pg8::cvt_pk_bf16(st[kt][8 * s2 + 2], st[kt][8 * s2 + 3]);
                         w.z = pg8::cvt_pk_bf16(st[kt][8 * s2 + 4], st[kt][8 * s2 + 5]); w.w = pg8::cvt_pk_bf16(st[kt][8 * s2 + 6], st[kt][8 * s2 + 7]); pf[qt][kt][s2] = __builtin_bit_cast(bf16x8, w); } }
@@ -1078,13 +1131,11 @@
             kvn = kv2; vvn = vv2;
             __syncthreads();
         }
-        const float sk = sink[head] * LOG2E;
         int r32z = r32, hiz = hi; asm volatile("" : "+v"(r32z), "+v"(hiz));
 #pragma unroll
         for (int qt = 0; qt < 2; ++qt) {
-            const float mn = fmaxf(mrun[qt], sk), alpha = exp2f(mrun[qt] - mn);
-            float l = lrun[qt]; l += lane_xor(l, lane, 32); l = l * alpha + exp2f(sk - mn);
-            const float inv = alpha / l;
+            float l = lrun[qt]; l += lane_xor(l, lane, 32);
+            const float inv = frcp(l);
             bf16* zr = Z + (size_t)(q0 + qt * 32 + r32z) * D + 1024 + head * 64;
 #pragma unroll
             for (int dt = 0; dt < 2; ++dt)
@@ -1153,7 +1204,7 @@
                     phase_attn<0>(lds, (const bf16*)(ws + WS_Q), (const bf16*)(ws + WS_KB), (const bf16*)(ws + WS_VB), (bf16*)(ws + WS_Z), inp(lds, I_SINK) + li * 16, bid, G, wv);
                     __syncthreads();
                     { const int idx = G == 256 ? (bid < 16 ? bid : (bid >= 24 ? bid - 8 : -1)) : bid, nidle = G == 256 ? 248 : G;
-                      bg_slot(ws, lds, L == 0 ? 0 : 3, idx, nidle, false, L == 0 ? BG0_PRO : 30, L == 0 ? 30 : 42, wv); }
+                      (void)idx; (void)nidle; }
                 }
             }
             SEAM(pb + 2);
@@ -1178,14 +1229,14 @@
                 __syncthreads();
                 phase_attn<1>(lds, (const bf16*)(ws + WS_Q), (const bf16*)(ws + WS_KB), (const bf16*)(ws + WS_VB), (bf16*)(ws + WS_Z), inp(lds, I_SINK) + li * 16, bid, G, wv);
                 __syncthreads();
-                { const int fi = tail_first(128, G); bg_slot(ws, lds, L == 0 ? 0 : 3, bid - fi, G - fi, false, L == 0 ? 30 : 42, L == 0 ? 66 : 65, wv); }
+                { const int fi = tail_first(128, G); bg_slot(ws, lds, L == 0 ? 0 : 3, bid - fi, G - fi, false, 30, L == 0 ? 66 : 53, wv); }
             }
             SEAM(pb + 4);
             if (IN(pb + 5)) { WSP;
                 pg8::Gemm g = pg8::mk_gemm((const bf16*)(ws + WS_Z), (const bf16*)(ws + WS_WOUTFA) + (size_t)li * D * D, D, D, D, 0, 0); pg8::OrderSplit S; S.init(32, 8, 1, G, bid, g.K); S.extra(4, 32, 8, 512);
                 EpiResid E{(bf16*)(ws + WS_X), MODL + 2 * D, MODC + 2 * D, (float*)(ws + WS_PART), L == 0 ? inp(lds, I_X) : (const float*)nullptr, (const bf16*)(ws + WS_X)};
                 pg8::gemm_phase<EpiResid, true>(lds, g, S, E, wv);
-                { const int fi = tail_first(256 + 32, G); bg_slot(ws, lds, L == 0 ? 0 : 3, bid - fi, G - fi, false, L == 0 ? 66 : 65, L == 0 ? 78 : 73, wv); }
+                { const int fi = tail_first(256 + 32, G); bg_slot(ws, lds, L == 0 ? 0 : 3, bid - fi, G - fi, false, L == 0 ? 66 : 53, L == 0 ? 78 : 61, wv); }
             }
             SEAM(pb + 5);
         } else {
@@ -1211,7 +1262,7 @@
                 if (PROBE == 13) phase_scan_sum<1, true>(lds, (const unsigned*)(ws + WS_LG), (float*)(ws + WS_HF), bid, G, wv);
                 if (PROBE == 14) phase_scan_sum<64, false>(lds, (const unsigned*)(ws + WS_LG), (float*)(ws + WS_HF), bid, G, wv); }
             SEAM(pb + 4);
-            if (IN(pb + 5)) { WSP; phase_scan_carry((const float*)(ws + WS_SCAN), (float*)(ws + WS_SCAN + 5 * MiB), bid, G, wv); }
+            if (IN(pb + 5)) { WSP; phase_scan_carry(lds, (const float*)(ws + WS_SCAN), (float*)(ws + WS_SCAN + 5 * MiB), bid, G, wv); }
             SEAM(pb + 5);
             if (IN(pb + 6)) { WSP; phase_scan_apply(lds, (const unsigned*)(ws + WS_LG), (const float*)(ws + WS_SCAN + 5 * MiB), (const bf16*)(ws + WS_GATE), (bf16*)(ws + WS_Z), bid, G, wv); if (PROBE == 9) phase_scan_apply(lds, (const unsigned*)(ws + WS_LG), (const float*)(ws + WS_SCAN + 5 * MiB), (const bf16*)(ws + WS_GATE), (bf16*)(ws + WS_Z), bid, G, wv); }
             SEAM(pb + 6);
@@ -1233,15 +1284,17 @@
             EpiConvAct E{(bf16*)(ws + WS_ACT), inp(lds, I_FCW) + (size_t)L * 3 * DFF2, inp(lds, I_FCB) + (size_t)L * DFF2, (LAS float*)(lds + EX_OFF), (LAS float*)(lds + WB_OFF)};
             pg8::gemm_phase<EpiConvAct, true>(lds, g, S, E, wv);
             if (PROBE == 1) { __syncthreads(); pg8::gemm_phase<EpiConvAct, true>(lds, g, S, E, wv); }
-            if (ctx_out) { const int fi = tail_first(33 * 44 + 44, G); bg_slot(ws, lds, L == 0 ? 0 : L + 1, bid - fi, G - fi, false, L == 0 ? 78 : (L == 1 ? 37 : 73), L == 0 ? 100 : (L == 1 ? 55 : 85), wv); }
-            mod_final(ws, L + 1, bid, G, wv);
+            if (ctx_out) { const int fi = tail_first(33 * 44 + 44, G); bg_slot(ws, lds, L == 0 ? 0 : L + 1, bid - fi, G - fi, false, L == 0 ? 78 : (L == 1 ? 37 : 61), L == 0 ? 100 : (L == 1 ? 55 : 76), wv); }
+            {
+                const int fi = tail_first(33 * 44 + (ctx_out ? 44 : 0), G);
+                if (G - fi >= 8) { if (bid >= fi) mod_final(ws, L + 1, bid - fi, G - fi, wv); } else mod_final(ws, L + 1, bid, G, wv); }
         }
         SEAM(pb + 9);
         if (IN(pb + 11)) { WSP;
             pg8::Gemm g = pg8::mk_gemm((const bf16*)(ws + WS_ACT), (const bf16*)(ws + WS_WDOWN) + (size_t)L * D * DFF, DFF, DFF, DFF, 0, 0); pg8::OrderSplit S; S.init(32, 8, 1, G, bid, g.K); if (ctx_out) S.extra(4, 32, 8, 1408);
             EpiResid E{(bf16*)(ws + WS_X), MODL + 5 * D, MODC + 5 * D, (float*)(ws + WS_PART), (const float*)nullptr, (const bf16*)(ws + WS_X)};
             pg8::gemm_phase<EpiResid, true>(lds, g, S, E, wv);
-            if (ctx_out) { const int fi = tail_first(256 + 32, G); bg_slot(ws, lds, L + 1, bid - fi, G - fi, false, L == 0 ? 30 : (L == 1 ? 55 : 85), 100, wv); }
+            if (ctx_out) { const int fi = tail_first(256 + 32, G); bg_slot(ws, lds, L + 1, bid - fi, G - fi, false, L == 0 ? 30 : (L == 1 ? 55 : 76), 100, wv); }
             if (PROBE == 16) { __syncthreads(); EpiResid E0{(bf16*)(ws + WS_X), (const float*)(ws + 524288), (const float*)(ws + 524288), (float*)(ws + WS_PART), (const float*)nullptr, (const bf16*)(ws + WS_X)}; pg8::gemm_phase<EpiResid, true>(lds, g, S, E0, wv); }
         }
         SEAM(pb + 11);
```
